# Kernel tuning notes

Measured on AMD Instinct MI355X. Metric: run time of the kernel, lower is better.

Reference implementation:

```python
"""One inference step (prompt group + sample group, same weights) of a YOCO-style hybrid decoder trunk.

Layer pattern (DEPTH=2): layer 0 = RMSNorm -> short gated convolution mixer -> residual, RMSNorm -> SwiGLU -> residual;
layer 1 = RMSNorm -> native sparse attention (compressed / selected / sliding-window branches, sigmoid-gated) -> residual,
RMSNorm -> SwiGLU -> residual; final RMSNorm. The NSA layer reads ONE shared K/V set (all three branches) projected
from the residual stream leaving the last short-conv layer (after its FFN). No positional encoding in attention (NoPE).

Inputs:
  x_prompt (BATCH, SEQ, D_MODEL), x_sample (DEC_BATCH, DEC_SEQ, D_MODEL)
  cache_cmp_kv, cache_slc_kv (N_POOL, PAGE_SIZE, 2, N_KV_HEADS, HEAD_DIM): paged raw K/V rows (k=0, v=1) of the
      compressed and selected branches, N_POOL = DEC_BATCH*N_PAGES + DEC_BATCH*N_PAGES//4
  state_win_kv (DEC_BATCH, min(WINDOW, PAST_LEN), 2, N_KV_HEADS, HEAD_DIM): last window-branch K/V rows
  state_conv (N_A, DEC_BATCH, CONV_W-1, D_CONV): last conv-input rows of each short-conv layer
  page_table (DEC_BATCH, N_PAGES) int32, then the weights.
Returns (y_prompt, y_sample, conv_p, conv_s, cmp_p, cmp_s, slc_p, slc_s, win_p, win_s):
  y_prompt (BATCH, SEQ, D_MODEL); y_sample (DEC_BATCH, DEC_SEQ, D_MODEL)
  conv_p (N_A, BATCH, CONV_W-1, D_CONV); conv_s (N_A, DEC_BATCH, CONV_W-1, D_CONV)
  cmp_p, slc_p (BATCH, SEQ, 2, N_KV_HEADS, HEAD_DIM): new rows; cmp_s, slc_s (DEC_BATCH, DEC_SEQ, 2, N_KV_HEADS, HEAD_DIM)
  win_p (BATCH, min(WINDOW, SEQ), 2, N_KV_HEADS, HEAD_DIM); win_s (DEC_BATCH, min(WINDOW, PAST_LEN+DEC_SEQ), 2, N_KV_HEADS, HEAD_DIM)
"""
import jax, jax.numpy as jnp
from jax import lax

D_MODEL = 1024
BATCH = 2
SEQ = 8192
DEPTH = 2
DEC_BATCH = 128
DEC_SEQ = 8
PAST_LEN = 2048
PAGE_SIZE = 128

N_A = DEPTH // 2
N_B = DEPTH - N_A
D_CONV = D_MODEL
CONV_W = 3
N_HEADS = 16
HEAD_DIM = D_MODEL // N_HEADS
N_KV_HEADS = 4
GROUP = N_HEADS // N_KV_HEADS
CMP_BLK = 32
CMP_STRIDE = 16
CMP_RATIO = CMP_BLK // CMP_STRIDE
CMP_HID = HEAD_DIM
SEL_BLK = 64
TOP_N = 16
WINDOW = 512
Q_BLK = 64
D_FF = ((8 * D_MODEL // 3 + 255) // 256) * 256
RMS_EPS = 1e-6
BIG = 1e9
NEG = -1e30


def rmsnorm(x, w):
    xf = x.astype(jnp.float32)
    y = xf * lax.rsqrt(jnp.mean(xf * xf, axis=-1, keepdims=True) + RMS_EPS)
    return (y * w.astype(jnp.float32)).astype(x.dtype)


def swiglu(x, w_in, w_out):
    g, u = jnp.split(x @ w_in, 2, axis=-1)
    return (jax.nn.silu(g) * u) @ w_out


def short_conv_mixer(xn, w_in, conv_w, w_out, prefix):
    b, c, u = jnp.split(xn @ w_in, 3, axis=-1)
    v = c * u
    vp = jnp.concatenate([prefix.astype(v.dtype), v], axis=1)
    T = v.shape[1]
    conv = conv_w[0] * vp[:, 0:T]
    for j in range(1, CONV_W):
        conv = conv + conv_w[j] * vp[:, j:j + T]
    return (b * conv) @ w_out, vp[:, -(CONV_W - 1):]


def masked_softmax(s, mask):
    s = jnp.where(mask, s, NEG)
    m = jnp.max(s, axis=-1, keepdims=True)
    e = jnp.where(mask, jnp.exp(s - m), 0.0)
    return e / jnp.maximum(jnp.sum(e, axis=-1, keepdims=True), 1e-30)


def shared_kv(h, kv_norm_w, kv_w):
    N, T, _ = h.shape
    return (rmsnorm(h, kv_norm_w) @ kv_w).reshape(N, T, 3, 2, N_KV_HEADS, HEAD_DIM)


def compress(kv, cmp_pe, cmp_w1, cmp_w2):
    N, L = kv.shape[:2]
    kv = jnp.pad(kv, ((0, 0), (0, (-L) % CMP_STRIDE), (0, 0), (0, 0), (0, 0)))
    C = kv.shape[1] // CMP_STRIDE
    NC = C - CMP_RATIO + 1
    chunks = kv.reshape(N, C, CMP_STRIDE, 2, N_KV_HEADS, HEAD_DIM)
    w1 = cmp_w1.reshape(2, CMP_RATIO, CMP_STRIDE, HEAD_DIM, CMP_HID)
    part = jnp.einsum('ncjkgd,krjdh->rnckgh', chunks, w1)
    pre = part[0, :, 0:NC]
    for r in range(1, CMP_RATIO):
        pre = pre + part[r, :, r:r + NC]
    pe_bias = jnp.einsum('kjd,kjdh->kh', cmp_pe, cmp_w1)
    hid = jax.nn.silu(pre + pe_bias[:, None, :])
    out = jnp.einsum('nckgh,khe->nckge', hid, cmp_w2)
    ends = jnp.arange(NC) * CMP_STRIDE + CMP_BLK - 1
    return out, ends


def sel_blocks(kv):
    N, L = kv.shape[:2]
    kv = jnp.pad(kv, ((0, 0), (0, (-L) % SEL_BLK), (0, 0), (0, 0), (0, 0)))
    kv = kv.reshape(N, -1, SEL_BLK, 2, N_KV_HEADS, HEAD_DIM)
    return jnp.moveaxis(kv, 4, 1)


def query_side(xn, w_in):
    N, T, _ = xn.shape
    proj = xn @ w_in
    q = proj[..., :N_HEADS * HEAD_DIM].reshape(N, T, N_KV_HEADS, GROUP, HEAD_DIM) * (HEAD_DIM ** -0.5)
    g = jax.nn.sigmoid(proj[..., N_HEADS * HEAD_DIM:].astype(jnp.float32)).astype(xn.dtype)
    return q, g.reshape(N, T, N_KV_HEADS, GROUP, 3)


def nsa_block(q, g, q_pos, kvc, cmp_end, kvs, kvw, kw_pos):
    N, T = q.shape[:2]
    s_c = jnp.einsum('ntgrd,ncgd->ntgrc', q, kvc[:, :, 0]).astype(jnp.float32)
    mask_c = (cmp_end[None, :] <= q_pos[:, None])[None, :, None, None, :]
    p_c = masked_softmax(s_c, mask_c)
    o_c = jnp.einsum('ntgrc,ncgd->ntgrd', p_c.astype(kvc.dtype), kvc[:, :, 1])
    NC = kvc.shape[1]
    NSEL = kvs.shape[2]
    c_start = jnp.arange(NC) * CMP_STRIDE
    s_start = jnp.arange(NSEL) * SEL_BLK
    overlap = jnp.clip(jnp.minimum(c_start[:, None] + CMP_BLK, s_start[None, :] + SEL_BLK)
                       - jnp.maximum(c_start[:, None], s_start[None, :]), 0, None)
    agg = overlap.astype(jnp.float32) / CMP_STRIDE
    imp = jnp.einsum('ntgrc,cj->ntgj', p_c, agg)
    valid = s_start[None, :] <= q_pos[:, None]
    cur = (q_pos // SEL_BLK)[:, None]
    j = jnp.arange(NSEL)[None, :]
    forced = (j == 0) | (j == cur) | (j == cur - 1)
    score = jnp.where((valid & forced)[None, :, None, :], BIG,
                      jnp.where(valid[None, :, None, :], imp, -BIG))
    _, idx = lax.top_k(score, min(TOP_N, NSEL))
    K = idx.shape[-1]
    n_ix = jnp.arange(N)[:, None, None, None]
    g_ix = jnp.arange(N_KV_HEADS)[None, None, :, None]
    sel = kvs[n_ix, g_ix, idx]
    sel = sel.reshape(N, T, N_KV_HEADS, K * SEL_BLK, 2, HEAD_DIM)
    tok = (idx[..., None] * SEL_BLK + jnp.arange(SEL_BLK)).reshape(N, T, N_KV_HEADS, K * SEL_BLK)
    mask_s = (tok <= q_pos[None, :, None, None])[:, :, :, None, :]
    s_s = jnp.einsum('ntgrd,ntgkd->ntgrk', q, sel[..., 0, :]).astype(jnp.float32)
    p_s = masked_softmax(s_s, mask_s)
    o_s = jnp.einsum('ntgrk,ntgkd->ntgrd', p_s.astype(sel.dtype), sel[..., 1, :])
    s_w = jnp.einsum('ntgrd,nkgd->ntgrk', q, kvw[:, :, 0]).astype(jnp.float32)
    mask_w = ((kw_pos[None, :] <= q_pos[:, None]) & (kw_pos[None, :] >= q_pos[:, None] - WINDOW)
              & (kw_pos[None, :] >= 0))[None, :, None, None, :]
    p_w = masked_softmax(s_w, mask_w)
    o_w = jnp.einsum('ntgrk,nkgd->ntgrd', p_w.astype(kvw.dtype), kvw[:, :, 1])
    return g[..., 0:1] * o_c + g[..., 1:2] * o_s + g[..., 2:3] * o_w


def nsa_prompt(xn, w_in, w_out, ctx):
    kvc, cmp_end, kvs, kvw = ctx
    N, T, _ = xn.shape
    q, g = query_side(xn, w_in)
    nb = T // Q_BLK
    kvw_pad = jnp.pad(kvw, ((0, 0), (WINDOW, 0), (0, 0), (0, 0), (0, 0)))

    def block(args):
        qb, gb, start = args
        q_pos = start + jnp.arange(Q_BLK)
        kw = lax.dynamic_slice_in_dim(kvw_pad, start, WINDOW + Q_BLK, axis=1)
        kw_pos = start - WINDOW + jnp.arange(WINDOW + Q_BLK)
        return nsa_block(qb, gb, q_pos, kvc, cmp_end, kvs, kw, kw_pos)

    def to_blocks(a):
        return a.reshape(N, nb, Q_BLK, *a.shape[2:]).swapaxes(0, 1)

    o = lax.map(block, (to_blocks(q), to_blocks(g), jnp.arange(nb) * Q_BLK))
    o = o.swapaxes(0, 1).reshape(N, T, N_HEADS * HEAD_DIM)
    return o @ w_out


def nsa_sample(xn, w_in, w_out, ctx):
    kvc, cmp_end, kvs, kvw, kw_pos = ctx
    N, T, _ = xn.shape
    q, g = query_side(xn, w_in)

    def step(args):
        qt, gt, pos = args
        return nsa_block(qt[:, None], gt[:, None], pos[None], kvc, cmp_end, kvs, kvw, kw_pos)[:, 0]

    o = lax.map(step, (q.swapaxes(0, 1), g.swapaxes(0, 1), PAST_LEN + jnp.arange(T)))
    o = o.swapaxes(0, 1).reshape(N, T, N_HEADS * HEAD_DIM)
    return o @ w_out


def prompt_kv_side(h, kv_norm_w, kv_w, cmp_pe, cmp_w1, cmp_w2):
    kv = shared_kv(h, kv_norm_w, kv_w)
    kvc, ends = compress(kv[:, :, 0], cmp_pe, cmp_w1, cmp_w2)
    kvs = sel_blocks(kv[:, :, 1])
    kvw = kv[:, :, 2]
    keep = min(WINDOW, h.shape[1])
    return (kvc, ends, kvs, kvw), (kv[:, :, 0], kv[:, :, 1], kvw[:, -keep:])


def sample_kv_side(h, cache_cmp_kv, cache_slc_kv, state_win_kv, page_table, kv_norm_w, kv_w, cmp_pe, cmp_w1, cmp_w2):
    N, T, _ = h.shape
    kv = shared_kv(h, kv_norm_w, kv_w)

    def past(pool):
        return pool[page_table].reshape(N, -1, 2, N_KV_HEADS, HEAD_DIM)

    full_cmp = jnp.concatenate([past(cache_cmp_kv), kv[:, :, 0]], axis=1)
    full_slc = jnp.concatenate([past(cache_slc_kv), kv[:, :, 1]], axis=1)
    kvc, ends = compress(full_cmp, cmp_pe, cmp_w1, cmp_w2)
    kvs = sel_blocks(full_slc)
    win = jnp.concatenate([state_win_kv, kv[:, :, 2]], axis=1)
    w_len = state_win_kv.shape[1]
    kw_pos = PAST_LEN - w_len + jnp.arange(w_len + T)
    keep = min(WINDOW, PAST_LEN + T)
    return (kvc, ends, kvs, win, kw_pos), (kv[:, :, 0], kv[:, :, 1], win[:, -keep:])


def trunk(x, conv_prefix, kv_side, nsa_mixer, norm_w, final_norm_w, a_in_w, a_conv_w, a_out_w,
          b_in_w, b_out_w, ffn_in_w, ffn_out_w):
    h = x
    conv_states = []
    ctx, kv_rows = None, None
    for l in range(DEPTH):
        xn = rmsnorm(h, norm_w[l, 0])
        if l < N_A:
            y, st = short_conv_mixer(xn, a_in_w[l], a_conv_w[l], a_out_w[l], conv_prefix[l])
            conv_states.append(st)
        else:
            if l == N_A:
                ctx, kv_rows = kv_side(h)
            y = nsa_mixer(xn, b_in_w[l - N_A], b_out_w[l - N_A], ctx)
        h = h + y
        h = h + swiglu(rmsnorm(h, norm_w[l, 1]), ffn_in_w[l], ffn_out_w[l])
    return rmsnorm(h, final_norm_w), jnp.stack(conv_states), kv_rows


def setup_inputs(seed: int = 0) -> dict:
    key = jax.random.key(seed)
    ks = jax.random.split(key, 24)
    f32 = jnp.float32

    def nrm(k, shape, scale):
        return jax.random.normal(k, shape, f32) * scale

    n_pages = PAST_LEN // PAGE_SIZE
    n_used = DEC_BATCH * n_pages
    n_pool = n_used + max(1, n_used // 4)
    page_table = jax.random.permutation(ks[0], n_pool)[:n_used].reshape(DEC_BATCH, n_pages).astype(jnp.int32)
    kv_row = (2, N_KV_HEADS, HEAD_DIM)
    qg = N_HEADS * HEAD_DIM + 3 * N_HEADS
    return {
        'x_prompt': nrm(ks[1], (BATCH, SEQ, D_MODEL), 1.0),
        'x_sample': nrm(ks[2], (DEC_BATCH, DEC_SEQ, D_MODEL), 1.0),
        'cache_cmp_kv': nrm(ks[3], (n_pool, PAGE_SIZE) + kv_row, 1.0),
        'cache_slc_kv': nrm(ks[4], (n_pool, PAGE_SIZE) + kv_row, 1.0),
        'state_win_kv': nrm(ks[5], (DEC_BATCH, min(WINDOW, PAST_LEN)) + kv_row, 1.0),
        'state_conv': nrm(ks[6], (N_A, DEC_BATCH, CONV_W - 1, D_CONV), 1.0),
        'page_table': page_table,
        'norm_w': 1.0 + nrm(ks[7], (DEPTH, 2, D_MODEL), 0.02),
        'final_norm_w': 1.0 + nrm(ks[8], (D_MODEL,), 0.02),
        'a_in_w': nrm(ks[9], (N_A, D_MODEL, 3 * D_CONV), D_MODEL ** -0.5),
        'a_conv_w': nrm(ks[10], (N_A, CONV_W, D_CONV), CONV_W ** -0.5),
        'a_out_w': nrm(ks[11], (N_A, D_CONV, D_MODEL), D_CONV ** -0.5),
        'b_in_w': nrm(ks[12], (N_B, D_MODEL, qg), D_MODEL ** -0.5),
        'b_out_w': nrm(ks[13], (N_B, N_HEADS * HEAD_DIM, D_MODEL), (N_HEADS * HEAD_DIM) ** -0.5),
        'kv_norm_w': 1.0 + nrm(ks[14], (D_MODEL,), 0.02),
        'kv_w': nrm(ks[15], (D_MODEL, 3 * 2 * N_KV_HEADS * HEAD_DIM), D_MODEL ** -0.5),
        'cmp_pe': nrm(ks[16], (2, CMP_BLK, HEAD_DIM), 0.1),
        'cmp_w1': nrm(ks[17], (2, CMP_BLK, HEAD_DIM, CMP_HID), (CMP_BLK * HEAD_DIM) ** -0.5),
        'cmp_w2': nrm(ks[18], (2, CMP_HID, HEAD_DIM), CMP_HID ** -0.5),
        'ffn_in_w': nrm(ks[19], (DEPTH, D_MODEL, 2 * D_FF), D_MODEL ** -0.5),
        'ffn_out_w': nrm(ks[20], (DEPTH, D_FF, D_MODEL), D_FF ** -0.5),
    }


def reference(x_prompt, x_sample, cache_cmp_kv, cache_slc_kv, state_win_kv, state_conv, page_table,
              norm_w, final_norm_w, a_in_w, a_conv_w, a_out_w, b_in_w, b_out_w, kv_norm_w, kv_w,
              cmp_pe, cmp_w1, cmp_w2, ffn_in_w, ffn_out_w):
    conv_zero = jnp.zeros((N_A, x_prompt.shape[0], CONV_W - 1, D_CONV), x_prompt.dtype)
    y_prompt, conv_p, kv_rows_p = trunk(
        x_prompt, conv_zero,
        lambda h: prompt_kv_side(h, kv_norm_w, kv_w, cmp_pe, cmp_w1, cmp_w2),
        nsa_prompt, norm_w, final_norm_w, a_in_w, a_conv_w, a_out_w, b_in_w, b_out_w, ffn_in_w, ffn_out_w)
    y_sample, conv_s, kv_rows_s = trunk(
        x_sample, state_conv,
        lambda h: sample_kv_side(h, cache_cmp_kv, cache_slc_kv, state_win_kv, page_table,
                                 kv_norm_w, kv_w, cmp_pe, cmp_w1, cmp_w2),
        nsa_sample, norm_w, final_norm_w, a_in_w, a_conv_w, a_out_w, b_in_w, b_out_w, ffn_in_w, ffn_out_w)
    cmp_p, slc_p, win_p = kv_rows_p
    cmp_s, slc_s, win_s = kv_rows_s
    return (y_prompt, y_sample, conv_p, conv_s, cmp_p, cmp_s, slc_p, slc_s, win_p, win_s)
```

## Files before the change

### kernel.hip

```cpp
#include <hip/hip_runtime.h>
#include <cstdio>
#include <cstdint>
namespace pg8 {
#define PG8_LAS __attribute__((address_space(3)))
typedef unsigned short bf16_t;
typedef short bf16x8 __attribute__((ext_vector_type(8)));
typedef float f32x4 __attribute__((ext_vector_type(4)));
typedef unsigned u32x4 __attribute__((ext_vector_type(4)));
constexpr int BM = 256, BK = 64, HALF = 128, HTB = HALF * BK * 2  , STAGE_BYTES = 8 * HTB, NXCD = 8, WGM = 8;

__host__ __device__ __forceinline__ int lds_byte(int r, int c) { const int st = (r >> 4) * 2 + (c >> 5), rr = r & 15, cc = c & 31, ob = rr * 64 + cc * 2; return st * 1024 + (ob ^ (((ob >> 9) & 1) << 5)); }
__host__ __device__ __forceinline__ void stage_rc(int b, int& R, int& C) { const int st = b / 1024, sb = b % 1024, swz = sb ^ (((sb >> 9) & 1) << 5); R = (st >> 1) * 16 + swz / 64; C = (st & 1) * 32 + (swz % 64) / 2; }
__host__ __device__ __forceinline__ int perm32(int rho) { const int n = rho >> 4, i = rho & 15; return 8 * (i >> 2) + 4 * n + (i & 3); }

struct Unit { int pm, pn; };
struct Gemm { const bf16_t* A; const bf16_t* Bt; int M, N, K; };

struct StaticOrder {
    int nM, nN, nwg, G, c;
    __host__ __device__ void init(int M, int N, int G_, int c_) { nM = M / BM; nN = N / BM; nwg = nM * nN; G = G_; c = c_; }
    __host__ __device__ bool next(int i, Unit& u) const {
        const long L = (long)i * G + c; if (L >= nwg) return false;
        int wgid = (int)L; { const int q = nwg / NXCD, r = nwg % NXCD, xcd = wgid % NXCD, off = wgid / NXCD; wgid = (xcd < r ? xcd * (q + 1) : r * (q + 1) + (xcd - r) * q) + off; }
        const int nig = WGM * nN, gid = wgid / nig, fm = gid * WGM, gsz = (nM - fm) < WGM ? (nM - fm) : WGM;
        u.pm = fm + ((wgid % nig) % gsz); u.pn = (wgid % nig) / gsz; return true;
    }
    __device__ __forceinline__ void a_ready(const Unit&) const {}
    __device__ __forceinline__ void done(const Unit&) const {}
};

__device__ __forceinline__ unsigned cvt_pk_bf16(float lo, float hi) { unsigned r; asm volatile("v_cvt_pk_bf16_f32 %0, %1, %2" : "=v"(r) : "v"(lo), "v"(hi)); return r; }
constexpr int E_MP = 16384;
constexpr float E_EPS = 1e-6f;
__device__ __forceinline__ float row_rstd16(const float* ssqp, int row, int fq) {
    const f32x4 p = *(const f32x4*)(ssqp + (size_t)row * 16 + fq * 4);
    float s = (p[0] + p[1]) + (p[2] + p[3]); s += __shfl_xor(s, 16); s += __shfl_xor(s, 32);
    return __builtin_amdgcn_rsqf(s * (1.0f / 1024.0f) + E_EPS);
}
__device__ __forceinline__ u32x4 pack8(const f32x4 a, const f32x4 b) { u32x4 w; w.x = cvt_pk_bf16(a[0], a[1]); w.y = cvt_pk_bf16(a[2], a[3]); w.z = cvt_pk_bf16(b[0], b[1]); w.w = cvt_pk_bf16(b[2], b[3]); return w; }

struct EpiAin {
    static constexpr bool PERM = true, AFTER_DRAIN = false;
    bf16_t* VB; bf16_t* BB; const float* rstd;
    __device__ __forceinline__ void operator()(const f32x4 (&acc)[2][2][4][2], const Unit& u, int wr, int wc, int fr, int fq) const {
        const int row0 = u.pm * BM + wr * 64 + fr;
        if (u.pn < 8) {
            const int ch = u.pn * 128 + wc * 32 + 8 * fq;
#pragma unroll
            for (int ai = 0; ai < 2; ++ai)
#pragma unroll
                for (int m = 0; m < 4; ++m) { const int row = row0 + ai * HALF + m * 16; const float r = rstd[row], r2 = r * r;
                    const f32x4 v0 = acc[ai][0][m][0] * acc[ai][1][m][0] * r2, v1 = acc[ai][0][m][1] * acc[ai][1][m][1] * r2;
                    *(u32x4*)(VB + (size_t)row * 1024 + ch) = pack8(v0, v1); }
        } else {
            const int ch = (u.pn - 8) * 256 + wc * 32 + 8 * fq;
#pragma unroll
            for (int ai = 0; ai < 2; ++ai)
#pragma unroll
                for (int m = 0; m < 4; ++m) { const int row = row0 + ai * HALF + m * 16; const float r = rstd[row];
#pragma unroll
                    for (int bj = 0; bj < 2; ++bj) *(u32x4*)(BB + (size_t)row * 1024 + ch + bj * HALF) = pack8(acc[ai][bj][m][0] * r, acc[ai][bj][m][1] * r); }
        }
    }
};
struct EpiRes {
    static constexpr bool PERM = true, AFTER_DRAIN = false;
    const float* base_p; const float* base_s; float* H; bf16_t* HB; float* ssqp;
    __device__ __forceinline__ void operator()(const f32x4 (&acc)[2][2][4][2], const Unit& u, int wr, int wc, int fr, int fq) const {
        const int row0 = u.pm * BM + wr * 64 + fr, col0 = u.pn * BM + wc * 32 + 8 * fq;
#pragma unroll
        for (int ai = 0; ai < 2; ++ai)
#pragma unroll
            for (int m = 0; m < 4; ++m) { const int row = row0 + ai * HALF + m * 16;
                const float* b = (row < E_MP ? base_p + (size_t)row * 1024 : base_s + (size_t)(row - E_MP) * 1024) + col0;
                float* h = H + (size_t)row * 1024 + col0; float ss = 0.f;
#pragma unroll
                for (int bj = 0; bj < 2; ++bj) {
                    const f32x4 h0 = *(const f32x4*)(b + bj * HALF) + acc[ai][bj][m][0], h1 = *(const f32x4*)(b + bj * HALF + 4) + acc[ai][bj][m][1];
                    *(f32x4*)(h + bj * HALF) = h0; *(f32x4*)(h + bj * HALF + 4) = h1;
                    if (HB) *(u32x4*)(HB + (size_t)row * 1024 + col0 + bj * HALF) = pack8(h0, h1);
                    ss += (h0[0] * h0[0] + h0[1] * h0[1]) + (h0[2] * h0[2] + h0[3] * h0[3]) + (h1[0] * h1[0] + h1[1] * h1[1]) + (h1[2] * h1[2] + h1[3] * h1[3]); }
                ss += __shfl_xor(ss, 16); ss += __shfl_xor(ss, 32);
                if (fq == 0 && ssqp) ssqp[(size_t)row * 16 + u.pn * 4 + wc] = ss;
                if (m & 1) asm volatile("" ::: "memory"); }
    }
};
struct EpiFfn {
    static constexpr bool PERM = true, AFTER_DRAIN = false;
    bf16_t* ACT; const float* ssqp;
    __device__ __forceinline__ void operator()(const f32x4 (&acc)[2][2][4][2], const Unit& u, int wr, int wc, int fr, int fq) const {
        const int row0 = u.pm * BM + wr * 64 + fr, ch = u.pn * 128 + wc * 32 + 8 * fq;
#pragma unroll
        for (int ai = 0; ai < 2; ++ai)
#pragma unroll
            for (int m = 0; m < 4; ++m) { const int row = row0 + ai * HALF + m * 16; const float r = row_rstd16(ssqp, row, fq);
                f32x4 o[2];
#pragma unroll
                for (int n = 0; n < 2; ++n)
#pragma unroll
                    for (int e = 0; e < 4; ++e) { const float g = acc[ai][0][m][n][e] * r, up = acc[ai][1][m][n][e] * r;
                        o[n][e] = g * up * __builtin_amdgcn_rcpf(1.0f + __builtin_amdgcn_exp2f(g * -1.4426950408889634f)); }
                *(u32x4*)(ACT + (size_t)row * 2816 + ch) = pack8(o[0], o[1]); }
    }
};
struct EpiKvq {
    static constexpr bool PERM = true, AFTER_DRAIN = false;
    bf16_t* KVB; bf16_t* QB; float* GT; const float* ssqp;
    float *cmp_p, *cmp_s, *slc_p, *slc_s, *win_p, *win_s;
    __device__ __forceinline__ void operator()(const f32x4 (&acc)[2][2][4][2], const Unit& u, int wr, int wc, int fr, int fq) const {
        const int row0 = u.pm * BM + wr * 64 + fr, cw = wc * 32 + 8 * fq;
#pragma unroll
        for (int ai = 0; ai < 2; ++ai)
#pragma unroll
            for (int m = 0; m < 4; ++m) { const int row = row0 + ai * HALF + m * 16; const float r = row_rstd16(ssqp, row, fq);
                if (u.pn < 6) {
                    const int br = u.pn >> 1; float* orow = nullptr;
                    if (row < E_MP) { if (br == 0) orow = cmp_p + (size_t)row * 512; else if (br == 1) orow = slc_p + (size_t)row * 512;
                        else { const int t = row & 8191; if (t >= 7680) orow = win_p + ((size_t)(row >> 13) * 512 + (t - 7680)) * 512; } }
                    else { const int rs = row - E_MP; if (br == 0) orow = cmp_s + (size_t)rs * 512; else if (br == 1) orow = slc_s + (size_t)rs * 512;
                        else orow = win_s + ((size_t)(rs >> 3) * 512 + 504 + (rs & 7)) * 512; }
#pragma unroll
                    for (int bj = 0; bj < 2; ++bj) { const int col = u.pn * BM + bj * HALF + cw; const f32x4 a = acc[ai][bj][m][0] * r, b = acc[ai][bj][m][1] * r;
                        *(u32x4*)(KVB + (size_t)row * 1536 + col) = pack8(a, b);
                        if (orow) { *(f32x4*)(orow + (col & 511)) = a; *(f32x4*)(orow + (col & 511) + 4) = b; } }
                } else if (u.pn < 10) {
#pragma unroll
                    for (int bj = 0; bj < 2; ++bj) { const int col = (u.pn - 6) * BM + bj * HALF + cw;
                        *(u32x4*)(QB + (size_t)row * 1024 + col) = pack8(acc[ai][0 + bj][m][0] * r, acc[ai][0 + bj][m][1] * r); }
                } else {
                    if (cw < 48) {
                        f32x4 s0, s1;
#pragma unroll
                        for (int e = 0; e < 4; ++e) { s0[e] = __builtin_amdgcn_rcpf(1.0f + __builtin_amdgcn_exp2f(acc[ai][0][m][0][e] * r * -1.4426950408889634f));
                                                      s1[e] = __builtin_amdgcn_rcpf(1.0f + __builtin_amdgcn_exp2f(acc[ai][0][m][1][e] * r * -1.4426950408889634f)); }
                        *(f32x4*)(GT + (size_t)row * 48 + cw) = s0; *(f32x4*)(GT + (size_t)row * 48 + cw + 4) = s1; }
                }
            }
    }
};
template <class Epi, class Sched, bool ALIGN_EPI = false, bool SP2 = false>
__device__ __forceinline__ void gemm_phase(PG8_LAS unsigned char* lds, const Gemm g, const Sched& S, const Epi& E) {
    const int tid = threadIdx.x, wid = __builtin_amdgcn_readfirstlane(tid >> 6), lane = tid & 63, wr = wid >> 2, wc = wid & 3, fr = lane & 15, fq = lane >> 4;
    const int K = g.K, nt = K / BK;
    unsigned voffA[2], voffB[2];
#pragma unroll
    for (int i = 0; i < 2; ++i) { int R, C; stage_rc(tid * 16 + i * 8192, R, C); const int Rb = Epi::PERM ? ((R & ~31) + perm32(R & 31)) : R;
        voffA[i] = (unsigned)(R * K + C) * 2u; voffB[i] = (unsigned)(Rb * K + C) * 2u; }
    const size_t kstep = (size_t)(BK * 2);
    const size_t hstep = (size_t)HALF * K * 2;
    const size_t tstep = 2 * hstep;
    const unsigned ldsw = (unsigned)wid * 1024u;
    const int aoff = lds_byte(wr * 64 + fr, fq * 8), boff = lds_byte(wc * 32 + fr, fq * 8);
#define PG8_SA(b, h) (((b) * 2 + (h)) * HTB)
#define PG8_SB(b, h) ((4 + (b) * 2 + (h)) * HTB)
#define PG8_STAGE(bufoff, gbase, voff) do { _Pragma("unroll") for (int _i = 0; _i < 2; ++_i) \
        __builtin_amdgcn_global_load_lds((const unsigned*)((const char*)(gbase) + (voff)[_i]), (PG8_LAS unsigned*)(lds + (bufoff) + ldsw + _i * 8192), 16, 0, 0); } while (0)
#define PG8_LDA(dst, b, h) do { _Pragma("unroll") for (int m = 0; m < 4; ++m) _Pragma("unroll") for (int k = 0; k < 2; ++k) dst[m][k] = *(const PG8_LAS bf16x8*)(lds + PG8_SA(b, h) + aoff + m * 2048 + k * 1024); } while (0)
#define PG8_LDB(dst, b, h) do { _Pragma("unroll") for (int n = 0; n < 2; ++n) _Pragma("unroll") for (int k = 0; k < 2; ++k) dst[n][k] = *(const PG8_LAS bf16x8*)(lds + PG8_SB(b, h) + boff + n * 2048 + k * 1024); } while (0)
#define PG8_MMA(ai, bj, At, Bt) do { __builtin_amdgcn_s_setprio(1); _Pragma("unroll") for (int m = 0; m < 4; ++m) _Pragma("unroll") for (int n = 0; n < 2; ++n) _Pragma("unroll") for (int k = 0; k < 2; ++k) \
        acc[ai][bj][m][n] = __builtin_amdgcn_mfma_f32_16x16x32_bf16(Bt[n][k], At[m][k], acc[ai][bj][m][n], 0, 0, 0); __builtin_amdgcn_s_setprio(0); } while (0)
#define PG8_WAIT_V(n) asm volatile("s_waitcnt vmcnt(" #n ")" ::: "memory")
#define PG8_WAIT_L(n) asm volatile("s_waitcnt lgkmcnt(" #n ")" ::: "memory")
#define PG8_BAR __builtin_amdgcn_s_barrier()
#define PG8_SCHED __builtin_amdgcn_sched_barrier(0)
    Unit cur, nxt; int ui = 0;
    if (!S.next(0, cur)) return;
    f32x4 acc[2][2][4][2];
#pragma unroll
    for (int a = 0; a < 2; ++a)
#pragma unroll
        for (int b = 0; b < 2; ++b)
#pragma unroll
            for (int m = 0; m < 4; ++m)
#pragma unroll
                for (int n = 0; n < 2; ++n) acc[a][b][m][n] = (f32x4){0.f, 0.f, 0.f, 0.f};
    bf16x8 At[4][2], B0[2][2], B1[2][2];
    const char* cA = (const char*)g.A + (size_t)cur.pm * tstep; const char* cB = (const char*)g.Bt + (size_t)cur.pn * tstep;
    S.a_ready(cur);
    if constexpr (SP2) {
        PG8_STAGE(PG8_SB(0, 0), cB, voffB); PG8_STAGE(PG8_SB(0, 1), cB + hstep, voffB); PG8_STAGE(PG8_SA(0, 0), cA, voffA); PG8_STAGE(PG8_SA(0, 1), cA + hstep, voffA);
        if (wr == 1) PG8_BAR;
        PG8_WAIT_V(2); PG8_BAR;
        PG8_STAGE(PG8_SB(1, 0), cB + kstep, voffB); PG8_STAGE(PG8_SA(1, 0), cA + kstep, voffA); PG8_STAGE(PG8_SB(1, 1), cB + hstep + kstep, voffB);
        PG8_WAIT_V(6); PG8_BAR;
    } else {
        PG8_STAGE(PG8_SB(0, 0), cB, voffB); PG8_STAGE(PG8_SA(0, 0), cA, voffA); PG8_STAGE(PG8_SB(0, 1), cB + hstep, voffB); PG8_STAGE(PG8_SA(0, 1), cA + hstep, voffA);
        if (wr == 1) PG8_BAR;
        PG8_WAIT_V(4); PG8_BAR;
        PG8_STAGE(PG8_SB(1, 0), cB + kstep, voffB); PG8_STAGE(PG8_SA(1, 0), cA + kstep, voffA); PG8_STAGE(PG8_SB(1, 1), cB + hstep + kstep, voffB);
        PG8_WAIT_V(6); PG8_BAR;
    }
    for (;;) {
        const bool has_next = S.next(ui + 1, nxt);
        const char* nA = has_next ? (const char*)g.A + (size_t)nxt.pm * tstep : cA; const char* nB = has_next ? (const char*)g.Bt + (size_t)nxt.pn * tstep : cB;
        for (int t = 0; t < nt; t += 2) {
            const bool last = (t == nt - 2);
            const char* a1 = cA + (size_t)(t + 1) * kstep;
            const char* a2 = last ? nA : cA + (size_t)(t + 2) * kstep; const char* b2 = last ? nB : cB + (size_t)(t + 2) * kstep;
            const char* a3 = a2 + kstep; const char* b3 = b2 + kstep;
            if (last && has_next) S.a_ready(nxt);
            if constexpr (SP2) {
            PG8_LDB(B0, 0, 0); PG8_LDB(B1, 0, 1); PG8_SCHED; PG8_LDA(At, 0, 0); PG8_STAGE(PG8_SA(1, 1), a1 + hstep, voffA);
            PG8_WAIT_V(8); PG8_WAIT_L(0); PG8_BAR; PG8_MMA(0, 0, At, B0); PG8_MMA(0, 1, At, B1); PG8_BAR; PG8_SCHED;
            PG8_LDA(At, 0, 1); PG8_STAGE(PG8_SB(0, 0), b2, voffB); PG8_STAGE(PG8_SB(0, 1), b2 + hstep, voffB); PG8_STAGE(PG8_SA(0, 0), a2, voffA);
            PG8_WAIT_V(8); PG8_WAIT_L(0); PG8_BAR; PG8_MMA(1, 0, At, B0); PG8_MMA(1, 1, At, B1); PG8_BAR; PG8_SCHED;
            PG8_LDB(B0, 1, 0); PG8_LDB(B1, 1, 1); PG8_SCHED; PG8_LDA(At, 1, 0); PG8_STAGE(PG8_SA(0, 1), a2 + hstep, voffA);
            PG8_WAIT_V(8); PG8_WAIT_L(0); PG8_BAR; PG8_MMA(0, 0, At, B0); PG8_MMA(0, 1, At, B1); PG8_BAR; PG8_SCHED;
            PG8_LDA(At, 1, 1); PG8_STAGE(PG8_SB(1, 0), b3, voffB); PG8_STAGE(PG8_SB(1, 1), b3 + hstep, voffB); PG8_STAGE(PG8_SA(1, 0), a3, voffA);
            PG8_WAIT_V(8); PG8_WAIT_L(0); PG8_BAR; PG8_MMA(1, 0, At, B0); PG8_MMA(1, 1, At, B1); PG8_BAR; PG8_SCHED;
            } else {
            PG8_LDB(B0, 0, 0); PG8_SCHED; PG8_LDA(At, 0, 0); PG8_STAGE(PG8_SA(1, 1), a1 + hstep, voffA);
            PG8_WAIT_L(8); PG8_BAR; PG8_WAIT_L(0); PG8_MMA(0, 0, At, B0); PG8_BAR; PG8_SCHED;
            PG8_LDB(B1, 0, 1); PG8_STAGE(PG8_SB(0, 0), b2, voffB);
            PG8_BAR; PG8_WAIT_L(0); PG8_MMA(0, 1, At, B1); PG8_BAR;
            PG8_LDA(At, 0, 1); PG8_STAGE(PG8_SA(0, 0), a2, voffA);
            PG8_BAR; PG8_WAIT_L(0); PG8_MMA(1, 0, At, B0); PG8_BAR; PG8_SCHED;
            PG8_STAGE(PG8_SB(0, 1), b2 + hstep, voffB);
            PG8_WAIT_V(6); PG8_BAR; PG8_MMA(1, 1, At, B1); PG8_BAR;
            PG8_LDB(B0, 1, 0); PG8_SCHED; PG8_LDA(At, 1, 0); PG8_STAGE(PG8_SA(0, 1), a2 + hstep, voffA);
            PG8_WAIT_L(8); PG8_BAR; PG8_WAIT_L(0); PG8_MMA(0, 0, At, B0); PG8_BAR; PG8_SCHED;
            PG8_LDB(B1, 1, 1); PG8_STAGE(PG8_SB(1, 0), b3, voffB);
            PG8_BAR; PG8_WAIT_L(0); PG8_MMA(0, 1, At, B1); PG8_BAR;
            PG8_LDA(At, 1, 1); PG8_STAGE(PG8_SA(1, 0), a3, voffA);
            PG8_BAR; PG8_WAIT_L(0); PG8_MMA(1, 0, At, B0); PG8_BAR; PG8_SCHED;
            PG8_STAGE(PG8_SB(1, 1), b3 + hstep, voffB);
            PG8_WAIT_V(6); PG8_BAR; PG8_MMA(1, 1, At, B1); PG8_BAR;
            }
        }
        if constexpr (ALIGN_EPI) { if (wr == 0) PG8_BAR; }
        if constexpr (!Epi::AFTER_DRAIN) { E(acc, cur, wr, wc, fr, fq); S.done(cur); }
        if (!has_next) break;
#pragma unroll
        for (int a = 0; a < 2; ++a)
#pragma unroll
            for (int b = 0; b < 2; ++b)
#pragma unroll
                for (int m = 0; m < 4; ++m)
#pragma unroll
                    for (int n = 0; n < 2; ++n) acc[a][b][m][n] = (f32x4){0.f, 0.f, 0.f, 0.f};
        cur = nxt; cA = nA; cB = nB; ++ui;
        if constexpr (ALIGN_EPI) { if (wr == 1) PG8_BAR; }
    }
    PG8_WAIT_V(0);
    if constexpr (!ALIGN_EPI) { if (wr == 0) PG8_BAR; }
    PG8_BAR;
    if constexpr (Epi::AFTER_DRAIN) { E.fused(acc, cur, wr, wc, fr, fq, lds, wid, lane); S.done(cur); }
#undef PG8_SA
#undef PG8_SB
#undef PG8_STAGE
#undef PG8_LDA
#undef PG8_LDB
#undef PG8_MMA
#undef PG8_WAIT_V
#undef PG8_WAIT_L
#undef PG8_BAR
#undef PG8_SCHED
}
}
#ifndef PG8_SP2
#define PG8_SP2 true
#endif
#ifndef PG8_ALIGN
#define PG8_ALIGN true
#endif
constexpr int NWAVES = 8;
constexpr int DM = 1024, TP = 8192, NBP = 2, MP = NBP * TP, NBS = 128, TS = 8, MS = NBS * TS, MT = MP + MS;
constexpr int DFF = 2816, NFF = 2 * DFF, NAIN = 3 * DM, NKVQ = 2816, NKV = 1536, PAST = 2048, NPAGE = 16, PAGE = 128;
constexpr int NCP = 511, NCS = 127;
constexpr float RMS_EPS = 1e-6f;
constexpr float QSCALE = 0.125f * 1.4426950408889634f;
constexpr size_t O_YP = 0, O_YS = O_YP + (size_t)MP * DM, O_CONVP = O_YS + (size_t)MS * DM, O_CONVS = O_CONVP + 2 * 2 * DM, O_CMPP = O_CONVS + (size_t)NBS * 2 * DM,
                 O_CMPS = O_CMPP + (size_t)MP * 512, O_SLCP = O_CMPS + (size_t)MS * 512, O_SLCS = O_SLCP + (size_t)MP * 512, O_WINP = O_SLCS + (size_t)MS * 512,
                 O_WINS = O_WINP + (size_t)NBP * 512 * 512, O_END = O_WINS + (size_t)NBS * 512 * 512;
static_assert(O_END == 69996544, "output size");
constexpr size_t MiB = 1u << 20;
constexpr size_t WS_CTL = 0, CTL_ZERO_BYTES = 1 * MiB;
constexpr size_t WS_WAIN = 2 * MiB, WS_WAOUT = 8 * MiB, WS_WFIN0 = 10 * MiB, WS_WFIN1 = 21 * MiB, WS_WFOUT0 = 32 * MiB, WS_WFOUT1 = 38 * MiB, WS_WKVQ = 44 * MiB, WS_WBOUT = 50 * MiB,
                 WS_W1T = 52 * MiB, WS_W2T = 53 * MiB, WS_PEB = 53 * MiB + 65536, WS_RSTD0 = 54 * MiB, WS_SSQ = 55 * MiB  , WS_GT = 60 * MiB  ,
                 WS_KCP = 64 * MiB  , WS_KCS = 65 * MiB  , WS_SELS = 82 * MiB,
                 WS_XB = 96 * MiB, WS_BB = 132 * MiB, WS_VB = 168 * MiB, WS_Z = 204 * MiB, WS_H = 240 * MiB, WS_HB = 312 * MiB, WS_ACT = 348 * MiB, WS_KVB = 444 * MiB, WS_QB = 496 * MiB, WS_O = 532 * MiB, WS_END = 568 * MiB;
static_assert(WS_XB + (size_t)MT * DM * 2 <= WS_BB && WS_H + (size_t)MT * DM * 4 <= WS_HB && WS_ACT + (size_t)MT * DFF * 2 <= WS_KVB && WS_KVB + (size_t)MT * NKV * 2 <= WS_QB && WS_O + (size_t)MT * DM * 2 <= WS_END, "ws map");
static_assert(WS_SSQ + 4 * (size_t)MT * 16 * 4 <= WS_GT && WS_GT + (size_t)MT * 48 * 4 <= WS_KCP && WS_KCS + (size_t)NBS * 128 * 512 * 2 <= WS_SELS, "ws map 2");
constexpr int CW_TMO = 0, CW_CODE = 1, CW_BAR = 4096;
constexpr int RING_OFF = 0, RING_BYTES = 155648, LDSCTL_OFF = RING_BYTES, MISC_OFF = LDSCTL_OFF + 320, LDS_BYTES = 159744;

#define GAS __attribute__((address_space(1)))
#define LAS __attribute__((address_space(3)))
typedef unsigned short bf16;
typedef unsigned v4u __attribute__((ext_vector_type(4)));
typedef unsigned v2u __attribute__((ext_vector_type(2)));
typedef float f32x4 __attribute__((ext_vector_type(4)));
typedef short bf16x8 __attribute__((ext_vector_type(8)));
typedef GAS unsigned gu32;
#define RLX_AGENT __ATOMIC_RELAXED, __HIP_MEMORY_SCOPE_AGENT
#define LDS_WAIT() asm volatile("s_waitcnt lgkmcnt(0)" ::: "memory")
#define VM_WAIT() asm volatile("s_waitcnt vmcnt(0)" ::: "memory")
__device__ __forceinline__ unsigned f2bf(float f) { unsigned u = __builtin_bit_cast(unsigned, f); return (u + 0x7fffu + ((u >> 16) & 1u)) >> 16; }
__device__ __forceinline__ unsigned pk2(float lo, float hi) { return f2bf(lo) | (f2bf(hi) << 16); }
__device__ __forceinline__ float bf2f(unsigned h) { return __builtin_bit_cast(float, h << 16); }
#define XB_TMO      128
#define XB_XCNT(j)  (256  + 64 * (j))
#define XB_XSUB(j)  (1280 + 64 * (j))
#define XB_XGEN(j)  (2304 + 64 * (j))
#define XB_TOP      3328
#define XB_TOPGEN   3392
#define XCD_BAR_WORDS 3456
#define XB_SPIN_CAP (1u << 18)

__device__ __forceinline__ unsigned xb_ld(unsigned* p)              { return __hip_atomic_load(p, __ATOMIC_RELAXED, __HIP_MEMORY_SCOPE_AGENT); }
__device__ __forceinline__ unsigned xb_add(unsigned* p, unsigned v) { return __hip_atomic_fetch_add(p, v, __ATOMIC_RELAXED, __HIP_MEMORY_SCOPE_AGENT); }
__device__ __forceinline__ unsigned xb_xcc_id() { return (unsigned)__builtin_amdgcn_s_getreg((3 << 11) | 20) & 0xFu; }
#define XB_SPIN(cond, bar) do { unsigned _sp = 0; while (cond) { __builtin_amdgcn_s_sleep(1); \
    if ((++_sp & 255u) == 0u) { if (xb_ld(&(bar)[XB_TMO])) break; if (_sp > XB_SPIN_CAP) { atomicAdd(&(bar)[XB_TMO], 1u); break; } } } } while (0)

struct XcdBarrier {
    unsigned* bar; unsigned x;
    volatile LAS unsigned* st;
};

__device__ __forceinline__ XcdBarrier xcd_barrier_post(unsigned* bar, volatile LAS unsigned* st) {
    XcdBarrier b; b.bar = bar; b.x = xb_xcc_id(); b.st = st;
    if (threadIdx.x == 0) (void)xb_add(&bar[XB_XCNT(b.x)], 1u);
    return b;
}
__device__ __forceinline__ void xcd_barrier_complete(unsigned* bar, unsigned x, unsigned& nloc, unsigned& nx) {
    const unsigned G = gridDim.x * gridDim.y * gridDim.z;
    unsigned sum, cnt, mine, sp = 0u;
    for (;;) {
        sum = 0u; cnt = 0u; mine = 0u;
#pragma unroll
        for (unsigned j = 0; j < 16; ++j) { const unsigned c = xb_ld(&bar[XB_XCNT(j)]); sum += c; cnt += (c > 0u) ? 1u : 0u; mine = (j == x) ? c : mine; }
        if (sum == G) break;
        __builtin_amdgcn_s_sleep(1);
        if ((++sp & 255u) == 0u) { if (xb_ld(&bar[XB_TMO])) break; if (sp > XB_SPIN_CAP) { atomicAdd(&bar[XB_TMO], 1u); break; } }
    }
    nloc = mine > 0u ? mine : 1u; nx = cnt > 0u ? cnt : 1u;
}

__device__ __forceinline__ void xcd_barrier(const XcdBarrier& b) {
    asm volatile("s_waitcnt vmcnt(0)" ::: "memory");
    __syncthreads();
    if (threadIdx.x == 0) {
        unsigned* bar = b.bar;
        __builtin_amdgcn_s_waitcnt(0);
        unsigned nloc = b.st[0], nx = b.st[1];
        if (nloc == 0u) { xcd_barrier_complete(bar, b.x, nloc, nx); b.st[0] = nloc; b.st[1] = nx; }
        const unsigned old = xb_add(&bar[XB_XSUB(b.x)], 1u);
        const unsigned gen = old / nloc;
        if (old + 1u == (gen + 1u) * nloc) {
            __builtin_amdgcn_fence(__ATOMIC_RELEASE, "agent");
            asm volatile("s_waitcnt vmcnt(0)" ::: "memory");
            const unsigned og = xb_add(&bar[XB_TOP], 1u);
            const unsigned tg = og / nx;
            if (og + 1u == (tg + 1u) * nx) xb_add(&bar[XB_TOPGEN], 1u);
            else XB_SPIN(xb_ld(&bar[XB_TOPGEN]) == tg, bar);
            __builtin_amdgcn_fence(__ATOMIC_ACQUIRE, "agent");
            xb_add(&bar[XB_XGEN(b.x)], 1u);
            asm volatile("s_waitcnt vmcnt(0)" ::: "memory");
        } else {
            XB_SPIN(xb_ld(&bar[XB_XGEN(b.x)]) == gen, bar);
            __builtin_amdgcn_fence(__ATOMIC_ACQUIRE, "agent");
            asm volatile("s_waitcnt vmcnt(0)" ::: "memory");
        }
    }
    __syncthreads();
}

struct Args { const float* in[21]; float* out; unsigned char* ws; int ph_lo, ph_hi; };
struct Frame {
    LAS unsigned char* lds; volatile LAS unsigned* MISC; gu32* ctl;
    int tid, lane, wave, vcu, G;
};
__device__ __forceinline__ float wave_sum(float v) {
#pragma unroll
    for (int o = 1; o < 64; o <<= 1) v += __shfl_xor(v, o);
    return v;
}
__device__ __forceinline__ void tr_item(const float* src, int ldsrc, int scol, int nvalid, const float* kscale, float cscale, bf16* dst, int K, int n0, int k0, LAS float* scr, int lane) {
#pragma unroll 8
    for (int i = 0; i < 32; ++i) { const int kk = 2 * i + (lane >> 5), c = lane & 31;
        float v = 0.f; if (c < nvalid) { v = src[(size_t)(k0 + kk) * ldsrc + scol + c] * cscale; if (kscale) v *= kscale[k0 + kk]; }
        scr[kk * 33 + c] = v; }
    LDS_WAIT(); asm volatile("" ::: "memory");
    const int c = lane & 7;
#pragma unroll
    for (int j = 0; j < 4; ++j) { const int n = (lane >> 3) + 8 * j; const LAS float* s = scr + (8 * c) * 33 + n;
        v4u o; o.x = pk2(s[0 * 33], s[1 * 33]); o.y = pk2(s[2 * 33], s[3 * 33]); o.z = pk2(s[4 * 33], s[5 * 33]); o.w = pk2(s[6 * 33], s[7 * 33]);
        *(GAS v4u*)(dst + (size_t)(n0 + n) * K + k0 + 8 * c) = o; }
    LDS_WAIT(); asm volatile("" ::: "memory");
}
enum { I_XP = 0, I_XS, I_CCMP, I_CSLC, I_SWIN, I_SCONV, I_PT, I_NORMW, I_FNORMW, I_AIN, I_ACONV, I_AOUT, I_BIN, I_BOUT, I_KVNORM, I_KVW, I_PE, I_W1, I_W2, I_FIN, I_FOUT };

__device__ __forceinline__ void p0_prologue(Frame& F, const Args& A) {
    unsigned char* ws = A.ws;
    LAS float* scr = (LAS float*)(F.lds + RING_OFF + F.wave * 16384);
    const int gw = F.vcu * NWAVES + F.wave, NGW = F.G * NWAVES;
    const float* normw = A.in[I_NORMW];
    constexpr int IT_AIN = (NAIN / 32) * (DM / 64), IT_SQ = (DM / 32) * (DM / 64), IT_FIN = (NFF / 32) * (DM / 64), IT_FOUT = (DM / 32) * (DFF / 64), IT_KVQ = (NKVQ / 32) * (DM / 64),
                  IT_W1 = 2 * (64 / 32) * (2048 / 64), IT_W2 = 2 * 2;
    constexpr int NITEMS = IT_AIN + 2 * IT_SQ + 2 * IT_FIN + 2 * IT_FOUT + IT_KVQ + IT_W1 + IT_W2;
    for (int it = gw; it < NITEMS; it += NGW) {
        int r = it;
        if (r < IT_AIN) { const int ng = r / 16, kb = r % 16, n0 = ng * 32, pn = n0 >> 8, w = n0 & 255;
            const int scol = pn < 8 ? (w < 128 ? 1024 + pn * 128 + w : 2048 + pn * 128 + (w - 128)) : (pn - 8) * 256 + w;
            tr_item(A.in[I_AIN], NAIN, scol, 32, normw, 1.f, (bf16*)(ws + WS_WAIN), DM, n0, kb * 64, scr, F.lane); continue; } r -= IT_AIN;
        if (r < IT_SQ) { const int ng = r / 16, kb = r % 16; tr_item(A.in[I_AOUT], DM, ng * 32, 32, nullptr, 1.f, (bf16*)(ws + WS_WAOUT), DM, ng * 32, kb * 64, scr, F.lane); continue; } r -= IT_SQ;
        if (r < IT_SQ) { const int ng = r / 16, kb = r % 16; tr_item(A.in[I_BOUT], DM, ng * 32, 32, nullptr, 1.f, (bf16*)(ws + WS_WBOUT), DM, ng * 32, kb * 64, scr, F.lane); continue; } r -= IT_SQ;
        if (r < 2 * IT_FIN) { const int l = r / IT_FIN, q = r % IT_FIN, ng = q / 16, kb = q % 16, n0 = ng * 32, pn = n0 >> 8, w = n0 & 255;
            const int scol = w < 128 ? pn * 128 + w : DFF + pn * 128 + (w - 128);
            tr_item(A.in[I_FIN] + (size_t)l * DM * NFF, NFF, scol, 32, normw + (l * 2 + 1) * DM, 1.f, (bf16*)(ws + (l ? WS_WFIN1 : WS_WFIN0)), DM, n0, kb * 64, scr, F.lane); continue; } r -= 2 * IT_FIN;
        if (r < 2 * IT_FOUT) { const int l = r / IT_FOUT, q = r % IT_FOUT, ng = q / 44, kb = q % 44;
            tr_item(A.in[I_FOUT] + (size_t)l * DFF * DM, DM, ng * 32, 32, nullptr, 1.f, (bf16*)(ws + (l ? WS_WFOUT1 : WS_WFOUT0)), DFF, ng * 32, kb * 64, scr, F.lane); continue; } r -= 2 * IT_FOUT;
        if (r < IT_KVQ) { const int ng = r / 16, kb = r % 16, n0 = ng * 32; bf16* dst = (bf16*)(ws + WS_WKVQ);
            if (n0 < NKV) tr_item(A.in[I_KVW], NKV, n0, 32, A.in[I_KVNORM], 1.f, dst, DM, n0, kb * 64, scr, F.lane);
            else if (n0 < NKV + 1024) tr_item(A.in[I_BIN], 1072, n0 - NKV, 32, normw + 2 * DM, QSCALE, dst, DM, n0, kb * 64, scr, F.lane);
            else { const int g0 = n0 - (NKV + 1024); const int nv = g0 >= 48 ? 0 : (48 - g0 < 32 ? 48 - g0 : 32);
                tr_item(A.in[I_BIN], 1072, 1024 + (nv ? g0 : 0), nv, normw + 2 * DM, 1.f, dst, DM, n0, kb * 64, scr, F.lane); }
            continue; } r -= IT_KVQ;
        if (r < IT_W1) { const int k = r / 64, q = r % 64, ng = q / 32, kb = q % 32;
            tr_item(A.in[I_W1] + (size_t)k * 2048 * 64, 64, ng * 32, 32, nullptr, 1.f, (bf16*)(ws + WS_W1T) + (size_t)k * 64 * 2048, 2048, ng * 32, kb * 64, scr, F.lane); continue; } r -= IT_W1;
        { const int k = r / 2, ng = r % 2;
            tr_item(A.in[I_W2] + (size_t)k * 64 * 64, 64, ng * 32, 32, nullptr, 1.f, (bf16*)(ws + WS_W2T) + (size_t)k * 64 * 64, 64, ng * 32, 0, scr, F.lane); }
    }
    for (int o = gw; o < 128; o += NGW) { const int k = o >> 6, h = o & 63; const float* pe = A.in[I_PE] + (size_t)k * 2048; const float* w1 = A.in[I_W1] + (size_t)k * 2048 * 64 + h;
        float s = 0.f; for (int i = F.lane; i < 2048; i += 64) s += pe[i] * w1[(size_t)i * 64];
        s = wave_sum(s); if (F.lane == 0) ((float*)(ws + WS_PEB))[o] = s; }
    for (int m = gw; m < MT; m += NGW) {
        const float* xrow = m < MP ? A.in[I_XP] + (size_t)m * DM : A.in[I_XS] + (size_t)(m - MP) * DM;
        const GAS f32x4* xr = (const GAS f32x4*)xrow + F.lane; f32x4 v[4]; float s = 0.f;
#pragma unroll
        for (int j = 0; j < 4; ++j) { v[j] = xr[64 * j]; s += (v[j].x * v[j].x + v[j].y * v[j].y) + (v[j].z * v[j].z + v[j].w * v[j].w); }
        s = wave_sum(s);
        GAS v2u* o8 = (GAS v2u*)((bf16*)(ws + WS_XB) + (size_t)m * DM) + F.lane;
#pragma unroll
        for (int j = 0; j < 4; ++j) { v2u w; w.x = pk2(v[j].x, v[j].y); w.y = pk2(v[j].z, v[j].w); o8[64 * j] = w; }
        if (F.lane == 0) ((float*)(ws + WS_RSTD0))[m] = __builtin_amdgcn_rsqf(s * (1.0f / DM) + RMS_EPS);
    }
    { const GAS f32x4* src = (const GAS f32x4*)A.in[I_SWIN]; GAS f32x4* dst = (GAS f32x4*)(A.out + O_WINS);
      const size_t per = (size_t)504 * 128, total = (size_t)NBS * per; const size_t gt = (size_t)F.vcu * 512 + F.tid, GT_ = (size_t)F.G * 512;
      for (size_t i = gt; i < total; i += GT_) { const size_t n = i / per, rem = i % per; dst[n * (512 * 128) + rem] = src[n * (512 * 128) + 8 * 128 + rem]; } }
}
__device__ __forceinline__ void p2_conv(Frame& F, const Args& A) {
    unsigned char* ws = A.ws; const bf16* VB = (const bf16*)(ws + WS_VB); const bf16* BB = (const bf16*)(ws + WS_BB); bf16* Z = (bf16*)(ws + WS_Z);
    const float* cw = A.in[I_ACONV]; const float* sc = A.in[I_SCONV];
    const size_t gt = (size_t)F.vcu * 512 + F.tid, GT_ = (size_t)F.G * 512, total = (size_t)MT * 128;
    for (size_t i = gt; i < total; i += GT_) {
        const int row = (int)(i >> 7), c8 = (int)(i & 127) * 8; int t, tlen; const float* pre = nullptr;
        if (row < MP) { t = row & (TP - 1); tlen = TP; } else { const int rs = row - MP; t = rs & 7; tlen = TS; pre = sc + (size_t)(rs >> 3) * 2 * DM; }
        const v4u vb = *(const GAS v4u*)(BB + (size_t)row * DM + c8), v2 = *(const GAS v4u*)(VB + (size_t)row * DM + c8);
        float f1[8], f0[8];
        if (t >= 1) { const v4u q = *(const GAS v4u*)(VB + (size_t)(row - 1) * DM + c8);
#pragma unroll
            for (int e = 0; e < 4; ++e) { f1[2 * e] = bf2f(q[e] & 0xffffu); f1[2 * e + 1] = bf2f(q[e] >> 16); } }
        else {
#pragma unroll
            for (int e = 0; e < 8; ++e) f1[e] = pre ? pre[DM + c8 + e] : 0.f; }
        if (t >= 2) { const v4u q = *(const GAS v4u*)(VB + (size_t)(row - 2) * DM + c8);
#pragma unroll
            for (int e = 0; e < 4; ++e) { f0[2 * e] = bf2f(q[e] & 0xffffu); f0[2 * e + 1] = bf2f(q[e] >> 16); } }
        else {
#pragma unroll
            for (int e = 0; e < 8; ++e) f0[e] = pre ? pre[(size_t)t * DM + c8 + e] : 0.f; }
        float z[8], vv[8];
#pragma unroll
        for (int e = 0; e < 4; ++e) { vv[2 * e] = bf2f(v2[e] & 0xffffu); vv[2 * e + 1] = bf2f(v2[e] >> 16); }
#pragma unroll
        for (int e = 0; e < 8; ++e) { const float b = bf2f((vb[e >> 1] >> ((e & 1) * 16)) & 0xffffu);
            z[e] = b * (cw[c8 + e] * f0[e] + cw[DM + c8 + e] * f1[e] + cw[2 * DM + c8 + e] * vv[e]); }
        v4u o; o.x = pk2(z[0], z[1]); o.y = pk2(z[2], z[3]); o.z = pk2(z[4], z[5]); o.w = pk2(z[6], z[7]);
        *(GAS v4u*)(Z + (size_t)row * DM + c8) = o;
        if (t >= tlen - 2) { float* dst = row < MP ? A.out + O_CONVP + ((size_t)(row >> 13) * 2 + (t - (tlen - 2))) * DM + c8
                                                  : A.out + O_CONVS + ((size_t)((row - MP) >> 3) * 2 + (t - (tlen - 2))) * DM + c8;
#pragma unroll
            for (int e = 0; e < 8; ++e) dst[e] = vv[e]; }
    }
}
__device__ __forceinline__ void p_final(Frame& F, const Args& A) {
    const float* H = (const float*)(A.ws + WS_H); const GAS f32x4* fw = (const GAS f32x4*)A.in[I_FNORMW] + F.lane;
    const int gw = F.vcu * NWAVES + F.wave, NGW = F.G * NWAVES;
    f32x4 w[4];
#pragma unroll
    for (int j = 0; j < 4; ++j) w[j] = fw[64 * j];
    for (int m = gw; m < MT; m += NGW) {
        const GAS f32x4* xr = (const GAS f32x4*)(H + (size_t)m * DM) + F.lane; f32x4 v[4]; float s = 0.f;
#pragma unroll
        for (int j = 0; j < 4; ++j) { v[j] = xr[64 * j]; s += (v[j].x * v[j].x + v[j].y * v[j].y) + (v[j].z * v[j].z + v[j].w * v[j].w); }
        const float r = __builtin_amdgcn_rsqf(wave_sum(s) * (1.0f / DM) + RMS_EPS);
        GAS f32x4* o = (GAS f32x4*)(A.out + (m < MP ? O_YP + (size_t)m * DM : O_YS + (size_t)(m - MP) * DM)) + F.lane;
#pragma unroll
        for (int j = 0; j < 4; ++j) o[64 * j] = v[j] * r * w[j];
    }
}
__device__ __forceinline__ void p_zero16(Frame& F, void* p, size_t bytes) {
    GAS v4u* d = (GAS v4u*)p; const size_t n = bytes / 16, gt = (size_t)F.vcu * 512 + F.tid, GT_ = (size_t)F.G * 512;
    for (size_t i = gt; i < n; i += GT_) d[i] = (v4u){0u, 0u, 0u, 0u};
}
constexpr int P7_IMG = 0, P7_IMG_BYTES = 144 * 512, P7_HID = P7_IMG_BYTES, P7_HID_STRIDE = 144;
constexpr int P7_UNITS_P = NBP * 64 * 2, P7_UNITS_S = NBS * NPAGE * 2, P7_UNITS = P7_UNITS_P + P7_UNITS_S;
__device__ __forceinline__ int p7_swz(int pos_l, int g, int dchunk) { return pos_l * 512 + g * 128 + ((dchunk ^ ((pos_l >> 4) & 3) ^ ((g >> 1) << 2)) << 4); }
__device__ __forceinline__ void p7_compress(Frame& F, const Args& A) {
    unsigned char* ws = A.ws; LAS unsigned char* img = F.lds + RING_OFF + P7_IMG; LAS unsigned char* hidp = F.lds + RING_OFF + P7_HID; LAS float* red = (LAS float*)img;
    const bf16* W1T = (const bf16*)(ws + WS_W1T); const bf16* W2T = (const bf16*)(ws + WS_W2T); const float* PEB = (const float*)(ws + WS_PEB);
    const bf16* KVB = (const bf16*)(ws + WS_KVB); const int* ptab = (const int*)A.in[I_PT]; const float* cache = A.in[I_CCMP];
    const int lane = F.lane, w = F.wave, tid = F.tid, l15 = lane & 15, lq = lane >> 4;
    for (int u = F.vcu; u < P7_UNITS; u += F.G) {
        const bool isp = u < P7_UNITS_P; int seq, seg, k;
        if (isp) { seq = u >> 7; seg = (u >> 1) & 63; k = u & 1; } else { const int v = u - P7_UNITS_P; seq = v >> 5; seg = (v >> 1) & 15; k = v & 1; }
        const int pos0 = seg * 128, plimit = isp ? TP : PAST, ntok = (isp ? seg == 63 : seg == 15) ? 7 : 8;
        if (isp) {
            v4u r[9];
#pragma unroll
            for (int i = 0; i < 9; ++i) { const int c = tid + i * 512, pos_l = c >> 5, g = (c >> 3) & 3, dc = c & 7, pos = pos0 + pos_l;
                r[i] = (v4u){0u, 0u, 0u, 0u}; if (pos < plimit) r[i] = *(const GAS v4u*)(KVB + ((size_t)seq * TP + pos) * NKV + k * 256 + g * 64 + dc * 8); }
#pragma unroll
            for (int i = 0; i < 9; ++i) { const int c = tid + i * 512, pos_l = c >> 5, g = (c >> 3) & 3, dc = c & 7; *(LAS v4u*)(img + p7_swz(pos_l, g, dc)) = r[i]; }
        } else {
            const int pgA = ptab[seq * NPAGE + seg], pgB = seg < 15 ? ptab[seq * NPAGE + seg + 1] : 0;
            f32x4 ra[9], rb[9];
#pragma unroll
            for (int i = 0; i < 9; ++i) { const int c = tid + i * 512, pos_l = c >> 5, g = (c >> 3) & 3, dc = c & 7, pos = pos0 + pos_l;
                ra[i] = (f32x4){0.f, 0.f, 0.f, 0.f}; rb[i] = ra[i];
                if (pos < plimit) { const float* s = cache + ((size_t)(pos_l < 128 ? pgA : pgB) * PAGE + (pos_l & 127)) * 512 + k * 256 + g * 64 + dc * 8; ra[i] = *(const GAS f32x4*)s; rb[i] = *(const GAS f32x4*)(s + 4); } }
#pragma unroll
            for (int i = 0; i < 9; ++i) { const int c = tid + i * 512, pos_l = c >> 5, g = (c >> 3) & 3, dc = c & 7;
                v4u o; o.x = pg8::cvt_pk_bf16(ra[i][0], ra[i][1]); o.y = pg8::cvt_pk_bf16(ra[i][2], ra[i][3]); o.z = pg8::cvt_pk_bf16(rb[i][0], rb[i][1]); o.w = pg8::cvt_pk_bf16(rb[i][2], rb[i][3]);
                *(LAS v4u*)(img + p7_swz(pos_l, g, dc)) = o; }
        }
        __syncthreads();
        f32x4 acc[2][4];
#pragma unroll
        for (int a = 0; a < 2; ++a)
#pragma unroll
            for (int b = 0; b < 4; ++b) acc[a][b] = (f32x4){0.f, 0.f, 0.f, 0.f};
#pragma unroll 2
        for (int kl = 0; kl < 8; ++kl) { const int ks = 8 * w + kl, j = ks >> 1, dh = ks & 1;
            bf16x8 bfr[4], afr[2];
#pragma unroll
            for (int nt = 0; nt < 4; ++nt) bfr[nt] = *(const GAS bf16x8*)(W1T + ((size_t)(k * 64 + nt * 16 + l15)) * 2048 + ks * 32 + lq * 8);
#pragma unroll
            for (int mt = 0; mt < 2; ++mt) { const int tok = mt * 4 + (l15 >> 2), g = l15 & 3, pos_l = 16 * tok + j; afr[mt] = *(const LAS bf16x8*)(img + p7_swz(pos_l, g, dh * 4 + lq)); }
#pragma unroll
            for (int mt = 0; mt < 2; ++mt)
#pragma unroll
                for (int nt = 0; nt < 4; ++nt) acc[mt][nt] = __builtin_amdgcn_mfma_f32_16x16x32_bf16(afr[mt], bfr[nt], acc[mt][nt], 0, 0, 0);
        }
        __syncthreads();
#pragma unroll
        for (int mt = 0; mt < 2; ++mt)
#pragma unroll
            for (int nt = 0; nt < 4; ++nt)
#pragma unroll
                for (int rg = 0; rg < 4; ++rg) red[(w * 32 + mt * 16 + 4 * lq + rg) * 64 + nt * 16 + l15] = acc[mt][nt][rg];
        __syncthreads();
        { const int row = tid >> 4, col = (tid & 15) * 4; f32x4 s = *(const LAS f32x4*)(red + row * 64 + col);
#pragma unroll
            for (int ww = 1; ww < 8; ++ww) s += *(const LAS f32x4*)(red + (ww * 32 + row) * 64 + col);
            const f32x4 pb = *(const GAS f32x4*)(PEB + k * 64 + col); float h[4];
#pragma unroll
            for (int e = 0; e < 4; ++e) { const float x = s[e] + pb[e]; h[e] = x * __builtin_amdgcn_rcpf(1.0f + __builtin_amdgcn_exp2f(x * -1.4426950408889634f)); }
            v2u o; o.x = pg8::cvt_pk_bf16(h[0], h[1]); o.y = pg8::cvt_pk_bf16(h[2], h[3]); *(LAS v2u*)(hidp + row * P7_HID_STRIDE + col * 2) = o; }
        __syncthreads();
        { const int mt = w >> 2, nt = w & 3; f32x4 a2 = (f32x4){0.f, 0.f, 0.f, 0.f};
#pragma unroll
            for (int k2 = 0; k2 < 2; ++k2) { const bf16x8 af = *(const LAS bf16x8*)(hidp + (mt * 16 + l15) * P7_HID_STRIDE + k2 * 64 + lq * 16);
                const bf16x8 bf = *(const GAS bf16x8*)(W2T + ((size_t)(k * 64 + nt * 16 + l15)) * 64 + k2 * 32 + lq * 8);
                a2 = __builtin_amdgcn_mfma_f32_16x16x32_bf16(af, bf, a2, 0, 0, 0); }
            const int tok = mt * 4 + lq; bf16* kc = isp ? (bf16*)(ws + WS_KCP) + (((size_t)seq * 512 + seg * 8 + tok) * 2 + k) * 256 : (bf16*)(ws + WS_KCS) + (((size_t)seq * 128 + seg * 8 + tok) * 2 + k) * 256;
#pragma unroll
            for (int rg = 0; rg < 4; ++rg) kc[rg * 64 + nt * 16 + l15] = (bf16)(tok < ntok ? f2bf(a2[rg]) : 0u); }
        __syncthreads();
    }
}
#define P7_BODY p7_compress(F, args);
constexpr int KT_STRIDE = 144, VT_STRIDE = 160;
constexpr float S_NEG = -1.0e30f, M_INIT = -1000.0f, RESC_THR = 8.0f;
typedef short s16x4 __attribute__((ext_vector_type(4)));
struct AttState { float m[2], l[2]; f32x4 o[2][4]; };
__device__ __forceinline__ void att_init(AttState& st) {
#pragma unroll
    for (int c = 0; c < 2; ++c) { st.m[c] = M_INIT; st.l[c] = 0.f;
#pragma unroll
        for (int d = 0; d < 4; ++d) st.o[c][d] = (f32x4){0.f, 0.f, 0.f, 0.f}; }
}
__device__ __forceinline__ s16x4 tr_read(const LAS unsigned char* p) { return __builtin_bit_cast(s16x4, __builtin_amdgcn_ds_read_tr16_b64_v4i16((LAS s16x4*)p)); }
template <int NKT, int MODE>
__device__ __forceinline__ void wave_block(const LAS unsigned char* kt, const LAS unsigned char* vt, const bf16x8 (&qf)[2][2], AttState& st, const float (&bias)[2], const bool (&act)[2],
                                           bool boundary, const int (&lo)[2], const int (&hi)[2], int lane, LAS float* imp_row0, int imp_blk0, int imp_stride) {
    const int l15 = lane & 15, lq = lane >> 4;
    if (!act[0] && !act[1]) return;
    bf16x8 kf[NKT][2];
#pragma unroll
    for (int t = 0; t < NKT; ++t)
#pragma unroll
        for (int ks = 0; ks < 2; ++ks) kf[t][ks] = *(const LAS bf16x8*)(kt + (t * 16 + l15) * KT_STRIDE + ks * 64 + lq * 16);
    bf16x8 pfr[2][NKT / 2];
#pragma unroll
    for (int c = 0; c < 2; ++c) {
        if (!act[c]) continue;
        const float c0 = bias[c] - st.m[c];
        f32x4 s[NKT];
#pragma unroll
        for (int t = 0; t < NKT; ++t) { s[t] = (f32x4){c0, c0, c0, c0};
            s[t] = __builtin_amdgcn_mfma_f32_16x16x32_bf16(kf[t][0], qf[c][0], s[t], 0, 0, 0);
            s[t] = __builtin_amdgcn_mfma_f32_16x16x32_bf16(kf[t][1], qf[c][1], s[t], 0, 0, 0); }
        if (boundary) { const int l2 = lo[c] - 4 * lq, h2 = hi[c] - 4 * lq;
#pragma unroll
            for (int t = 0; t < NKT; ++t)
#pragma unroll
                for (int r = 0; r < 4; ++r) { const int kk = t * 16 + r; if (kk < l2 || kk > h2) s[t][r] = S_NEG; } }
        float mx = s[0][0];
#pragma unroll
        for (int t = 0; t < NKT; ++t)
#pragma unroll
            for (int r = 0; r < 4; ++r) mx = fmaxf(mx, s[t][r]);
        mx = fmaxf(mx, __shfl_xor(mx, 16)); mx = fmaxf(mx, __shfl_xor(mx, 32));
        if (MODE == 1) {
            const float dl = fmaxf(mx, 0.f), f = __builtin_amdgcn_exp2f(-dl); st.m[c] += dl; float a = 0.f;
#pragma unroll
            for (int t = 0; t < NKT; ++t)
#pragma unroll
                for (int r = 0; r < 4; ++r) a += __builtin_amdgcn_exp2f(s[t][r] - dl);
            st.l[c] = st.l[c] * f + a;
            continue;
        }
        if (MODE == 0) {
            if (__any(mx > RESC_THR)) {
                const float dl = fmaxf(mx, 0.f), f = __builtin_amdgcn_exp2f(-dl); st.m[c] += dl; st.l[c] *= f;
#pragma unroll
                for (int t = 0; t < NKT; ++t) s[t] = s[t] - dl;
#pragma unroll
                for (int r = 0; r < 4; ++r) { const float fr = __shfl(f, 4 * lq + r);
#pragma unroll
                    for (int dt = 0; dt < 4; ++dt) st.o[c][dt][r] *= fr; }
            }
        }
        float a = 0.f;
#pragma unroll
        for (int t = 0; t < NKT; ++t)
#pragma unroll
            for (int r = 0; r < 4; ++r) { s[t][r] = __builtin_amdgcn_exp2f(s[t][r]); a += s[t][r]; }
        if (MODE == 0) st.l[c] += a;
        if (MODE == 2) {
            const float li = st.l[c];
#pragma unroll
            for (int t = 0; t < NKT; ++t) { s[t] = s[t] * li;
                float ia = 2.f * (s[t][0] + s[t][1] + s[t][2]) + s[t][3], ib = s[t][3];
                ia += __shfl_xor(ia, 1); ia += __shfl_xor(ia, 2); ib += __shfl_xor(ib, 1); ib += __shfl_xor(ib, 2);
                if ((l15 & 3) == 0) { LAS float* ir = imp_row0 + (c * 4 + (l15 >> 2)) * imp_stride + imp_blk0 + 4 * t + lq; atomicAdd((float*)ir, ia); atomicAdd((float*)(ir + 1), ib); } }
        }
#pragma unroll
        for (int G = 0; G < NKT / 2; ++G) {
            v4u pw; pw.x = pg8::cvt_pk_bf16(s[2 * G][0], s[2 * G][1]); pw.y = pg8::cvt_pk_bf16(s[2 * G][2], s[2 * G][3]); pw.z = pg8::cvt_pk_bf16(s[2 * G + 1][0], s[2 * G + 1][1]); pw.w = pg8::cvt_pk_bf16(s[2 * G + 1][2], s[2 * G + 1][3]);
            pfr[c][G] = __builtin_bit_cast(bf16x8, pw); }
    }
    if (MODE == 1) return;
    asm volatile("" ::: "memory");
    const LAS unsigned char* vb = vt + (4 * lq + (l15 >> 2)) * VT_STRIDE + (l15 & 3) * 8;
#pragma unroll
    for (int G = 0; G < NKT / 2; ++G) {
        bf16x8 vf[4];
#pragma unroll
        for (int dt = 0; dt < 4; ++dt) { const s16x4 a = tr_read(vb + (32 * G) * VT_STRIDE + dt * 32), b = tr_read(vb + (32 * G + 16) * VT_STRIDE + dt * 32);
            vf[dt] = (bf16x8){a[0], a[1], a[2], a[3], b[0], b[1], b[2], b[3]}; }
#pragma unroll
        for (int c = 0; c < 2; ++c) { if (!act[c]) continue;
#pragma unroll
            for (int dt = 0; dt < 4; ++dt) st.o[c][dt] = __builtin_amdgcn_mfma_f32_16x16x32_bf16(pfr[c][G], vf[dt], st.o[c][dt], 0, 0, 0); }
        asm volatile("" ::: "memory");
    }
}
__device__ __forceinline__ void att_finish(const AttState& st, int c, int lane, float (&linv)[4]) {
    float l = st.l[c]; l += __shfl_xor(l, 16); l += __shfl_xor(l, 32);
    const float li = 1.0f / fmaxf(l, 1e-30f);
#pragma unroll
    for (int r = 0; r < 4; ++r) linv[r] = __shfl(li, 4 * (lane >> 4) + r);
}
__device__ __forceinline__ void select_blocks(float v0, float v1, int cur, int lane, unsigned long long& sel0, unsigned long long& sel1) {
    const unsigned k0 = __float_as_uint(v0), k1 = __float_as_uint(v1);
    const bool e0 = lane >= 1 && lane <= cur - 2, e1 = (lane + 64) <= cur - 2;
    const int nforced = cur >= 2 ? 3 : cur + 1, need = 16 - nforced, nelig = cur - 2 > 0 ? cur - 2 : 0;
    unsigned long long s0 = 1ull, s1 = 0ull;
    if (cur < 64) s0 |= 1ull << cur; else s1 |= 1ull << (cur - 64);
    if (cur >= 1) { if (cur - 1 < 64) s0 |= 1ull << (cur - 1); else s1 |= 1ull << (cur - 65); }
    if (nelig <= need) { s0 |= __ballot(e0); s1 |= __ballot(e1); }
    else {
        unsigned T = 0u;
        for (int bit = 30; bit >= 0; --bit) { const unsigned cand = T | (1u << bit);
            const int cnt = __popcll(__ballot(e0 && k0 >= cand)) + __popcll(__ballot(e1 && k1 >= cand));
            if (cnt >= need) T = cand; }
        const unsigned long long g0 = __ballot(e0 && k0 > T), g1 = __ballot(e1 && k1 > T);
        unsigned long long q0 = __ballot(e0 && k0 == T), q1 = __ballot(e1 && k1 == T);
        int rem = need - (__popcll(g0) + __popcll(g1));
        s0 |= g0; s1 |= g1;
        while (rem > 0 && (q0 | q1)) { if (q0) { const unsigned long long b = q0 & (~q0 + 1ull); s0 |= b; q0 ^= b; } else { const unsigned long long b = q1 & (~q1 + 1ull); s1 |= b; q1 ^= b; } --rem; }
    }
    sel0 = s0; sel1 = s1;
}

__device__ __forceinline__ unsigned pick4(const unsigned (&a)[4], int i) { return i == 0 ? a[0] : i == 1 ? a[1] : i == 2 ? a[2] : a[3]; }
constexpr int P8_KT = 0, P8_VT = 2 * 64 * KT_STRIDE, P8_IMP = P8_VT + 2 * 64 * VT_STRIDE, P8_SELB = P8_IMP + 64 * 132 * 4, P8_OT = P8_SELB + 64 * 16, P8_END = P8_OT + 8 * 8192;
static_assert(P8_END <= RING_BYTES, "attention LDS");
__device__ __forceinline__ void p8_load(const bf16* kbase, const bf16* vbase, size_t row_stride, int tid, v4u& kr, v4u& vr) {
    asm volatile("" : "+v"(tid));
    const int row = tid >> 3, ch = tid & 7; kr = *(const GAS v4u*)(kbase + (size_t)row * row_stride + ch * 8); vr = *(const GAS v4u*)(vbase + (size_t)row * row_stride + ch * 8); }
__device__ __forceinline__ void p8_store(LAS unsigned char* kt, LAS unsigned char* vt, int tid, const v4u& kr, const v4u& vr) {
    asm volatile("" : "+v"(tid));
    const int row = tid >> 3, ch = tid & 7; *(LAS v4u*)(kt + row * KT_STRIDE + ch * 16) = kr; *(LAS v4u*)(vt + row * VT_STRIDE + ch * 16) = vr; }

__device__ __forceinline__ void p8_prompt_unit(Frame& F, const Args& A, int b, int qb, int g) {
    unsigned char* ws = A.ws; const bf16* KVB = (const bf16*)(ws + WS_KVB); const bf16* QB = (const bf16*)(ws + WS_QB); const bf16* KCP = (const bf16*)(ws + WS_KCP);
    const float* GT = (const float*)(ws + WS_GT); bf16* O = (bf16*)(ws + WS_O);
    LAS unsigned char* L = F.lds + RING_OFF; LAS float* IMP = (LAS float*)(L + P8_IMP); LAS unsigned* SELB = (LAS unsigned*)(L + P8_SELB);
    const int lane = F.lane, w = F.wave, tid = F.tid, l15 = lane & 15, lq = lane >> 4;
    const size_t rowbase = (size_t)b * TP + (size_t)qb * 64;
    bf16x8 qf[2][2];
#pragma unroll
    for (int c = 0; c < 2; ++c)
#pragma unroll
        for (int ks = 0; ks < 2; ++ks) qf[c][ks] = *(const GAS bf16x8*)(QB + (rowbase + 8 * w + 4 * c + (l15 >> 2)) * DM + g * 256 + (l15 & 3) * 64 + ks * 32 + lq * 8);
    int tl[2]; tl[0] = 8 * w + (l15 >> 2); tl[1] = tl[0] + 4;
    for (int i = lane; i < 8 * 132; i += 64) IMP[w * 8 * 132 + i] = 0.f;
    LAS float* OT = (LAS float*)(L + P8_OT) + w * 2048 + lane;
    AttState st; v4u kr, vr; const float zb[2] = {0.f, 0.f}; const bool on[2] = {true, true};
    auto combine = [&](int br) {
#pragma unroll
        for (int c = 0; c < 2; ++c) { float linv[4]; if (br == 0) {
#pragma unroll
                for (int r = 0; r < 4; ++r) linv[r] = 1.f; } else att_finish(st, c, lane, linv);
#pragma unroll
            for (int r = 0; r < 4; ++r) { const float gt = GT[(rowbase + 8 * w + 4 * c + lq) * 48 + g * 12 + r * 3 + br] * linv[r];
#pragma unroll
                for (int d = 0; d < 4; ++d) { LAS float* p = OT + ((c * 4 + d) * 4 + r) * 64; const float v = gt * st.o[c][d][r]; *p = br == 0 ? v : *p + v; } } }
    };
    const int ncv = 4 * qb + 3, ncb = (ncv + 63) >> 6;
    const bf16* kc0 = KCP + (size_t)b * 512 * 512 + g * 64;
    int clo[2] = {0, 0}, chi[2];
    att_init(st);
    for (int pass = 0; pass < 2; ++pass) {
        if (pass == 1) {
#pragma unroll
            for (int c = 0; c < 2; ++c) { float l = st.l[c]; l += __shfl_xor(l, 16); l += __shfl_xor(l, 32); st.l[c] = 1.0f / fmaxf(l, 1e-30f); } }
        __syncthreads();
        p8_load(kc0, kc0 + 256, 512, tid, kr, vr); p8_store(L + P8_KT, L + P8_VT, tid, kr, vr);
        __syncthreads();
        for (int blk = 0; blk < ncb; ++blk) {
            const int buf = blk & 1;
            if (blk + 1 < ncb) p8_load(kc0 + (size_t)(blk + 1) * 64 * 512, kc0 + (size_t)(blk + 1) * 64 * 512 + 256, 512, tid, kr, vr);
#pragma unroll
            for (int c = 0; c < 2; ++c) chi[c] = ((qb * 64 + tl[c] - 31) >> 4) - 64 * blk;
            if (pass == 0) wave_block<4, 1>(L + P8_KT + buf * 64 * KT_STRIDE, L + P8_VT + buf * 64 * VT_STRIDE, qf, st, zb, on, true, clo, chi, lane, nullptr, 0, 0);
            else           wave_block<4, 2>(L + P8_KT + buf * 64 * KT_STRIDE, L + P8_VT + buf * 64 * VT_STRIDE, qf, st, zb, on, true, clo, chi, lane, IMP + w * 8 * 132, blk * 16, 132);
            if (blk + 1 < ncb) p8_store(L + P8_KT + (buf ^ 1) * 64 * KT_STRIDE, L + P8_VT + (buf ^ 1) * 64 * VT_STRIDE, tid, kr, vr);
            __syncthreads();
        }
    }
    combine(0);
    LDS_WAIT();
    for (int t8 = 0; t8 < 8; ++t8) { const LAS float* ir = IMP + (w * 8 + t8) * 132; unsigned long long s0, s1;
        select_blocks(ir[lane], ir[lane + 64], qb, lane, s0, s1);
        if (lane == 0) { LAS unsigned* sb = SELB + (w * 8 + t8) * 4; sb[0] = (unsigned)s0; sb[1] = (unsigned)(s0 >> 32); sb[2] = (unsigned)s1; sb[3] = (unsigned)(s1 >> 32); } }
    LDS_WAIT();
    unsigned mysel[2][4], usel[2][4];
#pragma unroll
    for (int c = 0; c < 2; ++c)
#pragma unroll
        for (int i = 0; i < 4; ++i) { mysel[c][i] = SELB[tl[c] * 4 + i];
            usel[c][i] = __builtin_amdgcn_readfirstlane(SELB[(8 * w + 4 * c + 0) * 4 + i] | SELB[(8 * w + 4 * c + 1) * 4 + i] | SELB[(8 * w + 4 * c + 2) * 4 + i] | SELB[(8 * w + 4 * c + 3) * 4 + i]); }
    {
        att_init(st);
        const bf16* k0 = KVB + (size_t)b * TP * NKV + 512 + g * 64; int lo2[2] = {0, 0}, hi2[2] = {tl[0], tl[1]};
        __syncthreads();
        p8_load(k0, k0 + 256, NKV, tid, kr, vr); p8_store(L + P8_KT, L + P8_VT, tid, kr, vr);
        __syncthreads();
        for (int jb = 0; jb <= qb; ++jb) {
            const int buf = jb & 1;
            if (jb < qb) p8_load(k0 + (size_t)(jb + 1) * 64 * NKV, k0 + (size_t)(jb + 1) * 64 * NKV + 256, NKV, tid, kr, vr);
            float bias[2]; bool act[2];
#pragma unroll
            for (int c = 0; c < 2; ++c) { bias[c] = ((pick4(mysel[c], jb >> 5) >> (jb & 31)) & 1u) ? 0.f : S_NEG; act[c] = ((pick4(usel[c], jb >> 5) >> (jb & 31)) & 1u) != 0u; }
            wave_block<4, 0>(L + P8_KT + buf * 64 * KT_STRIDE, L + P8_VT + buf * 64 * VT_STRIDE, qf, st, bias, act, jb == qb, lo2, hi2, lane, nullptr, 0, 0);
            if (jb < qb) p8_store(L + P8_KT + (buf ^ 1) * 64 * KT_STRIDE, L + P8_VT + (buf ^ 1) * 64 * VT_STRIDE, tid, kr, vr);
            __syncthreads();
        }
        combine(1);
    }
    {
        att_init(st);
        const int jb0 = qb >= 8 ? qb - 8 : 0;
        const bf16* k0 = KVB + (size_t)b * TP * NKV + 1024 + g * 64;
        __syncthreads();
        p8_load(k0 + (size_t)jb0 * 64 * NKV, k0 + (size_t)jb0 * 64 * NKV + 256, NKV, tid, kr, vr); p8_store(L + P8_KT, L + P8_VT, tid, kr, vr);
        __syncthreads();
        for (int jb = jb0; jb <= qb; ++jb) {
            const int buf = (jb - jb0) & 1;
            if (jb < qb) p8_load(k0 + (size_t)(jb + 1) * 64 * NKV, k0 + (size_t)(jb + 1) * 64 * NKV + 256, NKV, tid, kr, vr);
            int lo2[2], hi2[2]; const bool low = (qb >= 8 && jb == qb - 8), top = (jb == qb);
#pragma unroll
            for (int c = 0; c < 2; ++c) { lo2[c] = low ? tl[c] : 0; hi2[c] = top ? tl[c] : 63; }
            wave_block<4, 0>(L + P8_KT + buf * 64 * KT_STRIDE, L + P8_VT + buf * 64 * VT_STRIDE, qf, st, zb, on, low || top, lo2, hi2, lane, nullptr, 0, 0);
            if (jb < qb) p8_store(L + P8_KT + (buf ^ 1) * 64 * KT_STRIDE, L + P8_VT + (buf ^ 1) * 64 * VT_STRIDE, tid, kr, vr);
            __syncthreads();
        }
        combine(2);
    }
#pragma unroll
    for (int c = 0; c < 2; ++c)
#pragma unroll
        for (int r = 0; r < 4; ++r)
#pragma unroll
            for (int d = 0; d < 4; ++d) O[(rowbase + 8 * w + 4 * c + lq) * DM + g * 256 + r * 64 + d * 16 + l15] = (bf16)f2bf(OT[((c * 4 + d) * 4 + r) * 64]);
}

constexpr int P8S_WAVE = 11008, P8S_KT = 0, P8S_VT = 32 * KT_STRIDE, P8S_IMP = P8S_VT + 32 * VT_STRIDE, P8S_OL = 8 * P8S_WAVE, P8S_ML = P8S_OL + 8 * 8192, P8S_END = P8S_ML + 8 * 256;
static_assert(P8S_IMP + 8 * 40 * 4 <= P8S_WAVE && P8S_END <= RING_BYTES, "sample attention LDS");
struct P8sRegs { f32x4 k[8], v[8]; };
__device__ __forceinline__ void p8s_load_f32(P8sRegs& R, const float* kp, const float* vp, int lane) {
    asm volatile("" : "+v"(lane)); const int r0 = lane >> 4, ch = lane & 15;
#pragma unroll
    for (int i = 0; i < 8; ++i) { R.k[i] = *(const GAS f32x4*)(kp + (size_t)(4 * i + r0) * 512 + ch * 4); R.v[i] = *(const GAS f32x4*)(vp + (size_t)(4 * i + r0) * 512 + ch * 4); }
}
__device__ __forceinline__ void p8s_store_f32(const P8sRegs& R, LAS unsigned char* kt, LAS unsigned char* vt, int lane) {
    asm volatile("" : "+v"(lane)); const int r0 = lane >> 4, ch = lane & 15;
#pragma unroll
    for (int i = 0; i < 8; ++i) { v2u a, b; a.x = pg8::cvt_pk_bf16(R.k[i][0], R.k[i][1]); a.y = pg8::cvt_pk_bf16(R.k[i][2], R.k[i][3]); b.x = pg8::cvt_pk_bf16(R.v[i][0], R.v[i][1]); b.y = pg8::cvt_pk_bf16(R.v[i][2], R.v[i][3]);
        *(LAS v2u*)(kt + (4 * i + r0) * KT_STRIDE + ch * 8) = a; *(LAS v2u*)(vt + (4 * i + r0) * VT_STRIDE + ch * 8) = b; }
}
__device__ __forceinline__ void p8s_stage_bf16(const bf16* kp, const bf16* vp, size_t stride, int nrows, LAS unsigned char* kt, LAS unsigned char* vt, int lane) {
    asm volatile("" : "+v"(lane));
    v4u rk[4], rv[4]; const int r0 = lane >> 3, ch = lane & 7;
#pragma unroll
    for (int i = 0; i < 4; ++i) { const int row = 8 * i + r0; rk[i] = (v4u){0u, 0u, 0u, 0u}; rv[i] = rk[i];
        if (row < nrows) { rk[i] = *(const GAS v4u*)(kp + (size_t)row * stride + ch * 8); rv[i] = *(const GAS v4u*)(vp + (size_t)row * stride + ch * 8); } }
#pragma unroll
    for (int i = 0; i < 4; ++i) { const int row = 8 * i + r0; *(LAS v4u*)(kt + row * KT_STRIDE + ch * 16) = rk[i]; *(LAS v4u*)(vt + row * VT_STRIDE + ch * 16) = rv[i]; }
}
__device__ __forceinline__ void p8_sample_pair(Frame& F, const Args& A, int u, bool valid) {
    unsigned char* ws = A.ws; const bf16* KVB = (const bf16*)(ws + WS_KVB); const bf16* QB = (const bf16*)(ws + WS_QB); const bf16* KCS = (const bf16*)(ws + WS_KCS);
    const float* GT = (const float*)(ws + WS_GT); bf16* O = (bf16*)(ws + WS_O); const int* ptab = (const int*)A.in[I_PT];
    const int n = u >> 2, g = u & 3, sp = F.wave & 3, q0 = F.wave & 4;
    LAS unsigned char* L = F.lds + RING_OFF + F.wave * P8S_WAVE; LAS unsigned char* kt = L + P8S_KT; LAS unsigned char* vt = L + P8S_VT; LAS float* IMP = (LAS float*)(L + P8S_IMP);
    LAS float* OL = (LAS float*)(F.lds + RING_OFF + P8S_OL); LAS float* ML = (LAS float*)(F.lds + RING_OFF + P8S_ML);
    const int lane = F.lane, l15 = lane & 15, lq = lane >> 4;
    const size_t rowbase = (size_t)MP + (size_t)n * TS;
    bf16x8 qf[2][2];
#pragma unroll
    for (int c = 0; c < 2; ++c)
#pragma unroll
        for (int ks = 0; ks < 2; ++ks) qf[c][ks] = *(const GAS bf16x8*)(QB + (rowbase + 4 * c + (l15 >> 2)) * DM + g * 256 + (l15 & 3) * 64 + ks * 32 + lq * 8);
    int tl[2]; tl[0] = l15 >> 2; tl[1] = tl[0] + 4;
    for (int i = lane; i < 8 * 40; i += 64) IMP[i] = 0.f;
    AttState st; const float zb[2] = {0.f, 0.f}; const bool on[2] = {true, true};
    f32x4 fin[2];
    auto publish = [&]() {
#pragma unroll
        for (int c = 0; c < 2; ++c) { float l = st.l[c]; l += __shfl_xor(l, 16); l += __shfl_xor(l, 32);
            if (lq == 0) { ML[((F.wave * 2 + c) * 16 + l15) * 2] = st.m[c]; ML[((F.wave * 2 + c) * 16 + l15) * 2 + 1] = l; }
#pragma unroll
            for (int d = 0; d < 4; ++d)
#pragma unroll
                for (int r = 0; r < 4; ++r) OL[(F.wave * 32 + (c * 4 + d) * 4 + r) * 64 + lane] = st.o[c][d][r]; }
    };
    auto merge = [&](int br) {
#pragma unroll
        for (int k = 0; k < 2; ++k) { const int p = 2 * sp + k, c = p >> 2, d = p & 3;
#pragma unroll
            for (int r = 0; r < 4; ++r) { const int qrow = 4 * lq + r; float mi[4], li[4], M = -3.0e38f;
#pragma unroll
                for (int i = 0; i < 4; ++i) { mi[i] = ML[(((q0 + i) * 2 + c) * 16 + qrow) * 2]; li[i] = ML[(((q0 + i) * 2 + c) * 16 + qrow) * 2 + 1]; M = fmaxf(M, mi[i]); }
                float Ls = 0.f, Os = 0.f;
#pragma unroll
                for (int i = 0; i < 4; ++i) { const float wgt = __builtin_amdgcn_exp2f(mi[i] - M); Ls += wgt * li[i]; Os += wgt * OL[((q0 + i) * 32 + (c * 4 + d) * 4 + r) * 64 + lane]; }
                const float gt = GT[(rowbase + 4 * c + lq) * 48 + g * 12 + r * 3 + br];
                fin[k][r] += gt * Os / fmaxf(Ls, 1e-30f); } }
    };
#define WSYNC() do { LDS_WAIT(); asm volatile("" ::: "memory"); } while (0)
    if (valid) {
    const bf16* kc0 = KCS + (size_t)n * 128 * 512 + g * 64;
    int clo[2] = {0, 0}, chi[2];
    att_init(st);
    for (int pass = 0; pass < 2; ++pass) {
        if (pass == 1) {
#pragma unroll
            for (int c = 0; c < 2; ++c) { float l = st.l[c]; l += __shfl_xor(l, 16); l += __shfl_xor(l, 32); st.l[c] = 1.0f / fmaxf(l, 1e-30f); } }
        for (int hb = 0; hb < 4; ++hb) {
            WSYNC(); p8s_stage_bf16(kc0 + (size_t)hb * 32 * 512, kc0 + (size_t)hb * 32 * 512 + 256, 512, 32, kt, vt, lane); WSYNC();
            chi[0] = 126 - 32 * hb; chi[1] = chi[0];
            if (pass == 0) wave_block<2, 1>(kt, vt, qf, st, zb, on, hb == 3, clo, chi, lane, nullptr, 0, 0);
            else           wave_block<2, 2>(kt, vt, qf, st, zb, on, hb == 3, clo, chi, lane, IMP, hb * 8, 40);
        }
    }
#pragma unroll
    for (int c = 0; c < 2; ++c)
#pragma unroll
        for (int d = 0; d < 4; ++d)
#pragma unroll
            for (int r = 0; r < 4; ++r) OL[(F.wave * 32 + (c * 4 + d) * 4 + r) * 64 + lane] = st.o[c][d][r];
    WSYNC();
#pragma unroll
    for (int k = 0; k < 2; ++k) { const int p = 2 * sp + k, c = p >> 2, d = p & 3;
#pragma unroll
        for (int r = 0; r < 4; ++r) fin[k][r] = GT[(rowbase + 4 * c + lq) * 48 + g * 12 + r * 3 + 0] * OL[(F.wave * 32 + (c * 4 + d) * 4 + r) * 64 + lane]; }
    }
    unsigned mysel[2][2] = {{0u, 0u}, {0u, 0u}};
    if (valid) {
    WSYNC();
    unsigned selw[8][2];
#pragma unroll
    for (int t8 = 0; t8 < 8; ++t8) { unsigned long long s0, s1; const float v0 = lane < 33 ? IMP[t8 * 40 + lane] : 0.f; select_blocks(v0, 0.f, 32, lane, s0, s1); selw[t8][0] = (unsigned)s0; selw[t8][1] = (unsigned)(s0 >> 32); }
#pragma unroll
    for (int c = 0; c < 2; ++c)
#pragma unroll
        for (int i = 0; i < 2; ++i) { const int tt = l15 >> 2; const unsigned a0 = selw[4 * c + 0][i], a1 = selw[4 * c + 1][i], a2 = selw[4 * c + 2][i], a3 = selw[4 * c + 3][i];
            mysel[c][i] = tt == 0 ? a0 : tt == 1 ? a1 : tt == 2 ? a2 : a3; }
    }
    __syncthreads();
    if (valid) {
        att_init(st);
        const float* cache = A.in[I_CSLC]; int lo2[2] = {0, 0}, hi2[2] = {tl[0], tl[1]};
        P8sRegs R;
        { const int pg = ptab[n * NPAGE + (sp >> 2)]; const float* kp = cache + ((size_t)pg * PAGE + (sp & 3) * 32) * 512 + g * 64; p8s_load_f32(R, kp, kp + 256, lane); }
        for (int hb = sp; hb < 64; hb += 4) {
            WSYNC(); p8s_store_f32(R, kt, vt, lane);
            if (hb + 4 < 64) { const int h2 = hb + 4, pg = ptab[n * NPAGE + (h2 >> 2)]; const float* kp = cache + ((size_t)pg * PAGE + (h2 & 3) * 32) * 512 + g * 64; p8s_load_f32(R, kp, kp + 256, lane); }
            WSYNC();
            const int jb = hb >> 1; float bias[2];
#pragma unroll
            for (int c = 0; c < 2; ++c) bias[c] = (((jb < 32 ? mysel[c][0] : mysel[c][1]) >> (jb & 31)) & 1u) ? 0.f : S_NEG;
            wave_block<2, 0>(kt, vt, qf, st, bias, on, false, lo2, hi2, lane, nullptr, 0, 0);
        }
        if (sp == 0) {
            WSYNC(); { const bf16* kp = KVB + rowbase * NKV + 512 + g * 64; p8s_stage_bf16(kp, kp + 256, NKV, 8, kt, vt, lane); } WSYNC();
            wave_block<2, 0>(kt, vt, qf, st, zb, on, true, lo2, hi2, lane, nullptr, 0, 0);
        }
        publish();
    }
    __syncthreads();
    if (valid) merge(1);
    __syncthreads();
    if (valid) {
        att_init(st);
        const float* sw = A.in[I_SWIN] + (size_t)n * 512 * 512 + g * 64;
        P8sRegs R;
        p8s_load_f32(R, sw + (size_t)sp * 32 * 512, sw + (size_t)sp * 32 * 512 + 256, lane);
        for (int hb = sp; hb < 16; hb += 4) {
            WSYNC(); p8s_store_f32(R, kt, vt, lane);
            if (hb + 4 < 16) p8s_load_f32(R, sw + (size_t)(hb + 4) * 32 * 512, sw + (size_t)(hb + 4) * 32 * 512 + 256, lane);
            WSYNC();
            int lo2[2], hi2[2];
#pragma unroll
            for (int c = 0; c < 2; ++c) { lo2[c] = tl[c] - 32 * hb; hi2[c] = 512 + tl[c] - 32 * hb; }
            wave_block<2, 0>(kt, vt, qf, st, zb, on, hb == 0, lo2, hi2, lane, nullptr, 0, 0);
        }
        if (sp == 0) {
            WSYNC(); { const bf16* kp = KVB + rowbase * NKV + 1024 + g * 64; p8s_stage_bf16(kp, kp + 256, NKV, 8, kt, vt, lane); } WSYNC();
            int lo2[2], hi2[2];
#pragma unroll
            for (int c = 0; c < 2; ++c) { lo2[c] = tl[c] - 512; hi2[c] = tl[c]; }
            wave_block<2, 0>(kt, vt, qf, st, zb, on, true, lo2, hi2, lane, nullptr, 0, 0);
        }
        publish();
    }
    __syncthreads();
    if (valid) { merge(2);
#pragma unroll
        for (int k = 0; k < 2; ++k) { const int p = 2 * sp + k, c = p >> 2, d = p & 3;
#pragma unroll
            for (int r = 0; r < 4; ++r) O[(rowbase + 4 * c + lq) * DM + g * 256 + r * 64 + d * 16 + l15] = (bf16)f2bf(fin[k][r]); } }
    __syncthreads();
#undef WSYNC
}
__device__ __forceinline__ void p8_attention(Frame& F, const Args& A) {
    for (int ub = 2 * F.vcu; ub < NBS * 4; ub += 2 * F.G) { const int u = ub + (F.wave >> 2); p8_sample_pair(F, A, u < NBS * 4 ? u : 0, u < NBS * 4); }
    __syncthreads();
    for (int u = F.vcu; u < NBP * 128 * 4; u += F.G) { const int qb = 127 - (u >> 3), b = (u >> 2) & 1, g = u & 3; p8_prompt_unit(F, A, b, qb, g); }
}
#define P8_BODY p8_attention(F, args);
constexpr int N_PHASES = 14;
__global__ void __launch_bounds__(NWAVES * 64, 2) yoco_fwd(Args args) {
    extern __shared__ __attribute__((aligned(16))) unsigned char lds[];
    Frame F;
    F.lds = (LAS unsigned char*)lds; F.MISC = (volatile LAS unsigned*)(F.lds + MISC_OFF);
    F.tid = threadIdx.x; F.lane = F.tid & 63; F.wave = __builtin_amdgcn_readfirstlane(F.tid >> 6);
    F.G = gridDim.x; { const int bx = blockIdx.x; F.vcu = (F.G % 8 == 0) ? (bx % 8) * (F.G / 8) + bx / 8 : bx; }
    unsigned char* ws = args.ws;
    F.ctl = (gu32*)(ws + WS_CTL);
    for (int u = F.tid; u < (LDS_BYTES - LDSCTL_OFF) / 4; u += NWAVES * 64) ((LAS unsigned*)(F.lds + LDSCTL_OFF))[u] = 0u;
    __syncthreads();
    const int lo = args.ph_lo, hi = args.ph_hi;
    const bool multi = (hi - lo) > 1;
    XcdBarrier bar; bar.bar = (unsigned*)(F.ctl + CW_BAR); bar.x = 0; bar.st = nullptr;
    if (multi) bar = xcd_barrier_post((unsigned*)(F.ctl + CW_BAR), F.MISC + 8);
#define IN(k) (lo <= (k) && (k) < hi)
#define SEAM(k) do { if (IN(k) && IN((k) + 1)) xcd_barrier(bar); } while (0)
    bf16* const XB = (bf16*)(ws + WS_XB); bf16* const BBp = (bf16*)(ws + WS_BB); bf16* const VBp = (bf16*)(ws + WS_VB); bf16* const Zp = (bf16*)(ws + WS_Z);
    float* const Hp = (float*)(ws + WS_H); bf16* const HBp = (bf16*)(ws + WS_HB); bf16* const ACTp = (bf16*)(ws + WS_ACT); bf16* const KVBp = (bf16*)(ws + WS_KVB);
    bf16* const QBp = (bf16*)(ws + WS_QB); bf16* const Op = (bf16*)(ws + WS_O); float* const GTp = (float*)(ws + WS_GT);
    float* const SSQ = (float*)(ws + WS_SSQ); constexpr size_t SSQ_STRIDE = (size_t)MT * 16;
    const int c = (int)blockIdx.x;

    if (IN(0)) { p0_prologue(F, args); }
    SEAM(0);
    if (IN(1)) { pg8::Gemm g{XB, (const bf16*)(ws + WS_WAIN), MT, NAIN, DM}; pg8::StaticOrder S; S.init(MT, NAIN, F.G, c);
        pg8::EpiAin E{VBp, BBp, (const float*)(ws + WS_RSTD0)};
        pg8::gemm_phase<pg8::EpiAin, pg8::StaticOrder, PG8_ALIGN, PG8_SP2>(F.lds + RING_OFF, g, S, E); }
    SEAM(1);
    if (IN(2)) { p2_conv(F, args); }
    SEAM(2);
    if (IN(3)) { pg8::Gemm g{Zp, (const bf16*)(ws + WS_WAOUT), MT, DM, DM}; pg8::StaticOrder S; S.init(MT, DM, F.G, c);
        pg8::EpiRes E{args.in[I_XP], args.in[I_XS], Hp, HBp, SSQ + 0 * SSQ_STRIDE};
        pg8::gemm_phase<pg8::EpiRes, pg8::StaticOrder, PG8_ALIGN, PG8_SP2>(F.lds + RING_OFF, g, S, E); }
    SEAM(3);
    if (IN(4)) { pg8::Gemm g{HBp, (const bf16*)(ws + WS_WFIN0), MT, NFF, DM}; pg8::StaticOrder S; S.init(MT, NFF, F.G, c);
        pg8::EpiFfn E{ACTp, SSQ + 0 * SSQ_STRIDE};
        pg8::gemm_phase<pg8::EpiFfn, pg8::StaticOrder, PG8_ALIGN, PG8_SP2>(F.lds + RING_OFF, g, S, E); }
    SEAM(4);
    if (IN(5)) { pg8::Gemm g{ACTp, (const bf16*)(ws + WS_WFOUT0), MT, DM, DFF}; pg8::StaticOrder S; S.init(MT, DM, F.G, c);
        pg8::EpiRes E{Hp, Hp + (size_t)MP * DM, Hp, HBp, SSQ + 1 * SSQ_STRIDE};
        pg8::gemm_phase<pg8::EpiRes, pg8::StaticOrder, PG8_ALIGN, PG8_SP2>(F.lds + RING_OFF, g, S, E); }
    SEAM(5);
    if (IN(6)) { pg8::Gemm g{HBp, (const bf16*)(ws + WS_WKVQ), MT, NKVQ, DM}; pg8::StaticOrder S; S.init(MT, NKVQ, F.G, c);
        pg8::EpiKvq E{KVBp, QBp, GTp, SSQ + 1 * SSQ_STRIDE, args.out + O_CMPP, args.out + O_CMPS, args.out + O_SLCP, args.out + O_SLCS, args.out + O_WINP, args.out + O_WINS};
        pg8::gemm_phase<pg8::EpiKvq, pg8::StaticOrder, PG8_ALIGN, PG8_SP2>(F.lds + RING_OFF, g, S, E); }
    SEAM(6);
    if (IN(7)) { P7_BODY }
    SEAM(7);
    if (IN(8)) { P8_BODY }
    SEAM(8);
    if (IN(9)) { pg8::Gemm g{Op, (const bf16*)(ws + WS_WBOUT), MT, DM, DM}; pg8::StaticOrder S; S.init(MT, DM, F.G, c);
        pg8::EpiRes E{Hp, Hp + (size_t)MP * DM, Hp, HBp, SSQ + 2 * SSQ_STRIDE};
        pg8::gemm_phase<pg8::EpiRes, pg8::StaticOrder, PG8_ALIGN, PG8_SP2>(F.lds + RING_OFF, g, S, E); }
    SEAM(9);
    if (IN(10)) { pg8::Gemm g{HBp, (const bf16*)(ws + WS_WFIN1), MT, NFF, DM}; pg8::StaticOrder S; S.init(MT, NFF, F.G, c);
        pg8::EpiFfn E{ACTp, SSQ + 2 * SSQ_STRIDE};
        pg8::gemm_phase<pg8::EpiFfn, pg8::StaticOrder, PG8_ALIGN, PG8_SP2>(F.lds + RING_OFF, g, S, E); }
    SEAM(10);
    if (IN(11)) { pg8::Gemm g{ACTp, (const bf16*)(ws + WS_WFOUT1), MT, DM, DFF}; pg8::StaticOrder S; S.init(MT, DM, F.G, c);
        pg8::EpiRes E{Hp, Hp + (size_t)MP * DM, Hp, nullptr, nullptr};
        pg8::gemm_phase<pg8::EpiRes, pg8::StaticOrder, PG8_ALIGN, PG8_SP2>(F.lds + RING_OFF, g, S, E); }
    SEAM(11);
    if (IN(12)) { p_final(F, args); }
#undef IN
#undef SEAM
}

#ifndef MK_PER_PHASE
#define MK_PER_PHASE 0
#endif
extern "C" void kernel_launch(void* const* d_in, const int* in_sizes, int n_in, void* d_out, int out_size, void* d_ws, size_t ws_size, hipStream_t stream) {
    static int grid = 0;
    if (grid == 0) {
        if (n_in != 21 || out_size != (int)O_END || ws_size < WS_END) { fprintf(stderr, "kernel_launch: unexpected shapes (n_in %d out %d ws %zu)\n", n_in, out_size, ws_size); grid = -1; return; }
        int dev = 0, cus = 0, per_cu = 0;
        if (hipGetDevice(&dev) != hipSuccess || hipDeviceGetAttribute(&cus, hipDeviceAttributeMultiprocessorCount, dev) != hipSuccess) { grid = -1; return; }
        if (hipFuncSetAttribute((const void*)yoco_fwd, hipFuncAttributeMaxDynamicSharedMemorySize, LDS_BYTES) != hipSuccess) { fprintf(stderr, "kernel_launch: hipFuncSetAttribute failed\n"); grid = -1; return; }
        if (hipOccupancyMaxActiveBlocksPerMultiprocessor(&per_cu, (const void*)yoco_fwd, NWAVES * 64, LDS_BYTES) != hipSuccess || per_cu < 1) { fprintf(stderr, "kernel_launch: occupancy query says %d\n", per_cu); }
        (void)hipGetLastError();
        grid = cus;
    }
    if (grid < 0) return;
    if (hipMemsetAsync((char*)d_ws + WS_CTL, 0, CTL_ZERO_BYTES, stream) != hipSuccess) return;
    Args a{};
    for (int i = 0; i < 21; ++i) a.in[i] = (const float*)d_in[i];
    a.out = (float*)d_out; a.ws = (unsigned char*)d_ws;
#if MK_PER_PHASE
    for (int p = 0; p < N_PHASES - 1; ++p) { a.ph_lo = p; a.ph_hi = p + 1; hipLaunchKernelGGL(yoco_fwd, dim3(grid), dim3(NWAVES * 64), LDS_BYTES, stream, a); }
#else
    a.ph_lo = 0; a.ph_hi = N_PHASES; hipLaunchKernelGGL(yoco_fwd, dim3(grid), dim3(NWAVES * 64), LDS_BYTES, stream, a);
#endif
}
```

Before: 2.362 ms.

## Overlap sample-row GEMM tails with next phases; bf16 residual stream

```diff
diff --git a/kernel.hip b/kernel.hip
--- a/kernel.hip
+++ b/kernel.hip
@@ -65,23 +65,25 @@
 };
 struct EpiRes {
     static constexpr bool PERM = true, AFTER_DRAIN = false;
-    const float* base_p; const float* base_s; float* H; bf16_t* HB; float* ssqp;
+    const bf16_t* base; bf16_t* HB; float* ssqp;
     __device__ __forceinline__ void operator()(const f32x4 (&acc)[2][2][4][2], const Unit& u, int wr, int wc, int fr, int fq) const {
         const int row0 = u.pm * BM + wr * 64 + fr, col0 = u.pn * BM + wc * 32 + 8 * fq;
 #pragma unroll
         for (int ai = 0; ai < 2; ++ai)
 #pragma unroll
-            for (int m = 0; m < 4; ++m) { const int row = row0 + ai * HALF + m * 16;
-                const float* b = (row < E_MP ? base_p + (size_t)row * 1024 : base_s + (size_t)(row - E_MP) * 1024) + col0;
-                float* h = H + (size_t)row * 1024 + col0; float ss = 0.f;
-#pragma unroll
-                for (int bj = 0; bj < 2; ++bj) {
-                    const f32x4 h0 = *(const f32x4*)(b + bj * HALF) + acc[ai][bj][m][0], h1 = *(const f32x4*)(b + bj * HALF + 4) + acc[ai][bj][m][1];
-                    *(f32x4*)(h + bj * HALF) = h0; *(f32x4*)(h + bj * HALF + 4) = h1;
-                    if (HB) *(u32x4*)(HB + (size_t)row * 1024 + col0 + bj * HALF) = pack8(h0, h1);
-                    ss += (h0[0] * h0[0] + h0[1] * h0[1]) + (h0[2] * h0[2] + h0[3] * h0[3]) + (h1[0] * h1[0] + h1[1] * h1[1]) + (h1[2] * h1[2] + h1[3] * h1[3]); }
-                ss += __shfl_xor(ss, 16); ss += __shfl_xor(ss, 32);
-                if (fq == 0 && ssqp) ssqp[(size_t)row * 16 + u.pn * 4 + wc] = ss;
+            for (int m = 0; m < 4; ++m) { const int row = row0 + ai * HALF + m * 16; const size_t off = (size_t)row * 1024 + col0; float ss = 0.f;
+#pragma unroll
+                for (int bj = 0; bj < 2; ++bj) { const u32x4 bw = *(const u32x4*)(base + off + bj * HALF);
+                    f32x4 h0, h1;
+                    h0[0] = __builtin_bit_cast(float, bw.x << 16) + acc[ai][bj][m][0][0]; h0[1] = __builtin_bit_cast(float, bw.x & 0xffff0000u) + acc[ai][bj][m][0][1];
+                    h0[2] = __builtin_bit_cast(float, bw.y << 16) + acc[ai][bj][m][0][2]; h0[3] = __builtin_bit_cast(float, bw.y & 0xffff0000u) + acc[ai][bj][m][0][3];
+                    h1[0] = __builtin_bit_cast(float, bw.z << 16) + acc[ai][bj][m][1][0]; h1[1] = __builtin_bit_cast(float, bw.z & 0xffff0000u) + acc[ai][bj][m][1][1];
+                    h1[2] = __builtin_bit_cast(float, bw.w << 16) + acc[ai][bj][m][1][2]; h1[3] = __builtin_bit_cast(float, bw.w & 0xffff0000u) + acc[ai][bj][m][1][3];
+                    const u32x4 o = pack8(h0, h1); *(u32x4*)(HB + off + bj * HALF) = o;
+                    if (ssqp) { const float r0 = __builtin_bit_cast(float, o.x << 16), r1 = __builtin_bit_cast(float, o.x & 0xffff0000u), r2 = __builtin_bit_cast(float, o.y << 16), r3 = __builtin_bit_cast(float, o.y & 0xffff0000u),
+                                            r4 = __builtin_bit_cast(float, o.z << 16), r5 = __builtin_bit_cast(float, o.z & 0xffff0000u), r6 = __builtin_bit_cast(float, o.w << 16), r7 = __builtin_bit_cast(float, o.w & 0xffff0000u);
+                        ss += (r0 * r0 + r1 * r1) + (r2 * r2 + r3 * r3) + (r4 * r4 + r5 * r5) + (r6 * r6 + r7 * r7); } }
+                if (ssqp) { ss += __shfl_xor(ss, 16); ss += __shfl_xor(ss, 32); if (fq == 0) ssqp[(size_t)row * 16 + u.pn * 4 + wc] = ss; }
                 if (m & 1) asm volatile("" ::: "memory"); }
     }
 };
@@ -137,6 +139,14 @@
                 }
             }
     }
+};
+
+struct SubOrder {
+    int pm0, nM, nwg, Gs, cl;
+    __host__ __device__ void init(int pm0_, int nM_, int nN_, int Gs_, int cl_) { pm0 = pm0_; nM = nM_; nwg = nM_ * nN_; Gs = Gs_; cl = cl_; }
+    __host__ __device__ bool next(int i, Unit& u) const { if (cl < 0 || cl >= Gs) return false; const int L = i * Gs + cl; if (L >= nwg) return false; u.pm = pm0 + L % nM; u.pn = L / nM; return true; }
+    __device__ __forceinline__ void a_ready(const Unit&) const {}
+    __device__ __forceinline__ void done(const Unit&) const {}
 };
 template <class Epi, class Sched, bool ALIGN_EPI = false, bool SP2 = false>
 __device__ __forceinline__ void gemm_phase(PG8_LAS unsigned char* lds, const Gemm g, const Sched& S, const Epi& E) {
@@ -278,10 +288,10 @@
 constexpr size_t WS_WAIN = 2 * MiB, WS_WAOUT = 8 * MiB, WS_WFIN0 = 10 * MiB, WS_WFIN1 = 21 * MiB, WS_WFOUT0 = 32 * MiB, WS_WFOUT1 = 38 * MiB, WS_WKVQ = 44 * MiB, WS_WBOUT = 50 * MiB,
                  WS_W1T = 52 * MiB, WS_W2T = 53 * MiB, WS_PEB = 53 * MiB + 65536, WS_RSTD0 = 54 * MiB, WS_SSQ = 55 * MiB  , WS_GT = 60 * MiB  ,
                  WS_KCP = 64 * MiB  , WS_KCS = 65 * MiB  , WS_SELS = 82 * MiB,
-                 WS_XB = 96 * MiB, WS_BB = 132 * MiB, WS_VB = 168 * MiB, WS_Z = 204 * MiB, WS_H = 240 * MiB, WS_HB = 312 * MiB, WS_ACT = 348 * MiB, WS_KVB = 444 * MiB, WS_QB = 496 * MiB, WS_O = 532 * MiB, WS_END = 568 * MiB;
-static_assert(WS_XB + (size_t)MT * DM * 2 <= WS_BB && WS_H + (size_t)MT * DM * 4 <= WS_HB && WS_ACT + (size_t)MT * DFF * 2 <= WS_KVB && WS_KVB + (size_t)MT * NKV * 2 <= WS_QB && WS_O + (size_t)MT * DM * 2 <= WS_END, "ws map");
+                 WS_XB = 96 * MiB, WS_BB = 132 * MiB, WS_VB = 168 * MiB, WS_Z = 204 * MiB, WS_H = 240 * MiB, WS_HB = 312 * MiB, WS_ACT = 348 * MiB, WS_KVB = 444 * MiB, WS_QB = 496 * MiB, WS_O = 532 * MiB, WS_OTG = 568 * MiB  , WS_END = 600 * MiB;
+static_assert(WS_XB + (size_t)MT * DM * 2 <= WS_BB && WS_H + (size_t)MT * DM * 4 <= WS_HB && WS_ACT + (size_t)MT * DFF * 2 <= WS_KVB && WS_KVB + (size_t)MT * NKV * 2 <= WS_QB && WS_O + (size_t)MT * DM * 2 <= WS_OTG, "ws map");
 static_assert(WS_SSQ + 4 * (size_t)MT * 16 * 4 <= WS_GT && WS_GT + (size_t)MT * 48 * 4 <= WS_KCP && WS_KCS + (size_t)NBS * 128 * 512 * 2 <= WS_SELS, "ws map 2");
-constexpr int CW_TMO = 0, CW_CODE = 1, CW_BAR = 4096;
+constexpr int CW_TMO = 0, CW_CODE = 1, CW_Q8 = 64, CW_BAR = 4096;
 constexpr int RING_OFF = 0, RING_BYTES = 155648, LDSCTL_OFF = RING_BYTES, MISC_OFF = LDSCTL_OFF + 320, LDS_BYTES = 159744;
 
 #define GAS __attribute__((address_space(1)))
@@ -436,16 +446,24 @@
         for (int j = 0; j < 4; ++j) { v2u w; w.x = pk2(v[j].x, v[j].y); w.y = pk2(v[j].z, v[j].w); o8[64 * j] = w; }
         if (F.lane == 0) ((float*)(ws + WS_RSTD0))[m] = __builtin_amdgcn_rsqf(s * (1.0f / DM) + RMS_EPS);
     }
-    { const GAS f32x4* src = (const GAS f32x4*)A.in[I_SWIN]; GAS f32x4* dst = (GAS f32x4*)(A.out + O_WINS);
-      const size_t per = (size_t)504 * 128, total = (size_t)NBS * per; const size_t gt = (size_t)F.vcu * 512 + F.tid, GT_ = (size_t)F.G * 512;
-      for (size_t i = gt; i < total; i += GT_) { const size_t n = i / per, rem = i % per; dst[n * (512 * 128) + rem] = src[n * (512 * 128) + 8 * 128 + rem]; } }
-}
-__device__ __forceinline__ void p2_conv(Frame& F, const Args& A) {
+}
+__device__ __forceinline__ void p_wincopy(Frame& F, const Args& A, int cu_lo, int cu_cnt) {
+    const int cu = (int)blockIdx.x - cu_lo; if (cu < 0 || cu >= cu_cnt) return;
+    const GAS f32x4* src = (const GAS f32x4*)A.in[I_SWIN]; GAS f32x4* dst = (GAS f32x4*)(A.out + O_WINS);
+    const size_t per = (size_t)504 * 128, total = (size_t)NBS * per; const size_t gt = (size_t)cu * 512 + F.tid, GT_ = (size_t)cu_cnt * 512;
+    for (size_t i = gt; i < total; i += 4 * GT_) { f32x4 v[4];
+#pragma unroll
+        for (int j = 0; j < 4; ++j) { const size_t ii = i + j * GT_; if (ii < total) { const size_t n = ii / per, rem = ii % per; v[j] = __builtin_nontemporal_load(src + n * (512 * 128) + 8 * 128 + rem); } }
+#pragma unroll
+        for (int j = 0; j < 4; ++j) { const size_t ii = i + j * GT_; if (ii < total) { const size_t n = ii / per, rem = ii % per; __builtin_nontemporal_store(v[j], dst + n * (512 * 128) + rem); } } }
+}
+__device__ __forceinline__ void p2_conv(Frame& F, const Args& A, int row_lo, int row_hi, int cu_lo, int cu_cnt) {
     unsigned char* ws = A.ws; const bf16* VB = (const bf16*)(ws + WS_VB); const bf16* BB = (const bf16*)(ws + WS_BB); bf16* Z = (bf16*)(ws + WS_Z);
     const float* cw = A.in[I_ACONV]; const float* sc = A.in[I_SCONV];
-    const size_t gt = (size_t)F.vcu * 512 + F.tid, GT_ = (size_t)F.G * 512, total = (size_t)MT * 128;
+    const int cu = (int)blockIdx.x - cu_lo; if (cu < 0 || cu >= cu_cnt) return;
+    const size_t gt = (size_t)cu * 512 + F.tid, GT_ = (size_t)cu_cnt * 512, total = (size_t)(row_hi - row_lo) * 128;
     for (size_t i = gt; i < total; i += GT_) {
-        const int row = (int)(i >> 7), c8 = (int)(i & 127) * 8; int t, tlen; const float* pre = nullptr;
+        const int row = row_lo + (int)(i >> 7), c8 = (int)(i & 127) * 8; int t, tlen; const float* pre = nullptr;
         if (row < MP) { t = row & (TP - 1); tlen = TP; } else { const int rs = row - MP; t = rs & 7; tlen = TS; pre = sc + (size_t)(rs >> 3) * 2 * DM; }
         const v4u vb = *(const GAS v4u*)(BB + (size_t)row * DM + c8), v2 = *(const GAS v4u*)(VB + (size_t)row * DM + c8);
         float f1[8], f0[8];
@@ -475,75 +493,99 @@
             for (int e = 0; e < 8; ++e) dst[e] = vv[e]; }
     }
 }
-__device__ __forceinline__ void p_final(Frame& F, const Args& A) {
-    const float* H = (const float*)(A.ws + WS_H); const GAS f32x4* fw = (const GAS f32x4*)A.in[I_FNORMW] + F.lane;
-    const int gw = F.vcu * NWAVES + F.wave, NGW = F.G * NWAVES;
+__device__ __forceinline__ void p_final(Frame& F, const Args& A, int row_lo, int row_hi, int cu_lo, int cu_cnt) {
+    const bf16* HB = (const bf16*)(A.ws + WS_HB); const GAS f32x4* fw = (const GAS f32x4*)A.in[I_FNORMW];
+    const int cu = (int)blockIdx.x - cu_lo; if (cu < 0 || cu >= cu_cnt) return;
+    const int gw = cu * NWAVES + F.wave, NGW = cu_cnt * NWAVES;
     f32x4 w[4];
 #pragma unroll
-    for (int j = 0; j < 4; ++j) w[j] = fw[64 * j];
-    for (int m = gw; m < MT; m += NGW) {
-        const GAS f32x4* xr = (const GAS f32x4*)(H + (size_t)m * DM) + F.lane; f32x4 v[4]; float s = 0.f;
-#pragma unroll
-        for (int j = 0; j < 4; ++j) { v[j] = xr[64 * j]; s += (v[j].x * v[j].x + v[j].y * v[j].y) + (v[j].z * v[j].z + v[j].w * v[j].w); }
+    for (int j = 0; j < 4; ++j) w[j] = fw[4 * F.lane + j];
+    for (int m = row_lo + gw; m < row_hi; m += NGW) {
+        const GAS v4u* xr = (const GAS v4u*)(HB + (size_t)m * DM) + 2 * F.lane; const v4u a = xr[0], b = xr[1]; f32x4 v[4]; float s = 0.f;
+        v[0] = (f32x4){bf2f(a.x & 0xffffu), bf2f(a.x >> 16), bf2f(a.y & 0xffffu), bf2f(a.y >> 16)}; v[1] = (f32x4){bf2f(a.z & 0xffffu), bf2f(a.z >> 16), bf2f(a.w & 0xffffu), bf2f(a.w >> 16)};
+        v[2] = (f32x4){bf2f(b.x & 0xffffu), bf2f(b.x >> 16), bf2f(b.y & 0xffffu), bf2f(b.y >> 16)}; v[3] = (f32x4){bf2f(b.z & 0xffffu), bf2f(b.z >> 16), bf2f(b.w & 0xffffu), bf2f(b.w >> 16)};
+#pragma unroll
+        for (int j = 0; j < 4; ++j) s += (v[j].x * v[j].x + v[j].y * v[j].y) + (v[j].z * v[j].z + v[j].w * v[j].w);
         const float r = __builtin_amdgcn_rsqf(wave_sum(s) * (1.0f / DM) + RMS_EPS);
-        GAS f32x4* o = (GAS f32x4*)(A.out + (m < MP ? O_YP + (size_t)m * DM : O_YS + (size_t)(m - MP) * DM)) + F.lane;
-#pragma unroll
-        for (int j = 0; j < 4; ++j) o[64 * j] = v[j] * r * w[j];
+        GAS f32x4* o = (GAS f32x4*)(A.out + (m < MP ? O_YP + (size_t)m * DM : O_YS + (size_t)(m - MP) * DM)) + 4 * F.lane;
+#pragma unroll
+        for (int j = 0; j < 4; ++j) o[j] = v[j] * r * w[j];
     }
 }
 __device__ __forceinline__ void p_zero16(Frame& F, void* p, size_t bytes) {
     GAS v4u* d = (GAS v4u*)p; const size_t n = bytes / 16, gt = (size_t)F.vcu * 512 + F.tid, GT_ = (size_t)F.G * 512;
     for (size_t i = gt; i < n; i += GT_) d[i] = (v4u){0u, 0u, 0u, 0u};
 }
-constexpr int P7_IMG = 0, P7_IMG_BYTES = 144 * 512, P7_HID = P7_IMG_BYTES, P7_HID_STRIDE = 144;
-constexpr int P7_UNITS_P = NBP * 64 * 2, P7_UNITS_S = NBS * NPAGE * 2, P7_UNITS = P7_UNITS_P + P7_UNITS_S;
+constexpr int P7_IMG_BYTES = 144 * 512, P7_HID = 2 * P7_IMG_BYTES, P7_HID_STRIDE = 144;
+static_assert(P7_HID + 32 * P7_HID_STRIDE <= RING_BYTES, "compress LDS");
 __device__ __forceinline__ int p7_swz(int pos_l, int g, int dchunk) { return pos_l * 512 + g * 128 + ((dchunk ^ ((pos_l >> 4) & 3) ^ ((g >> 1) << 2)) << 4); }
-__device__ __forceinline__ void p7_compress(Frame& F, const Args& A) {
-    unsigned char* ws = A.ws; LAS unsigned char* img = F.lds + RING_OFF + P7_IMG; LAS unsigned char* hidp = F.lds + RING_OFF + P7_HID; LAS float* red = (LAS float*)img;
+struct P7Unit { int isp, seq, seg; };
+__device__ __forceinline__ bool p7_unit(int i, int cu2, int ncu2, P7Unit& U) {
+    if (i == 0) { if (cu2 >= NBP * 64) return false; U.isp = 1; U.seq = cu2 >> 6; U.seg = cu2 & 63; return true; }
+    const int v = (i - 1) * ncu2 + cu2; if (v >= NBS * NPAGE) return false; U.isp = 0; U.seq = v >> 4; U.seg = v & 15; return true;
+}
+struct P7Batch { f32x4 a[3], b[3]; };
+template <int C0, int NCH> __device__ __forceinline__ void p7_load(P7Batch& R, const P7Unit& U, int k, const Args& A, int tid) {
+    asm volatile("" : "+v"(tid));
+    const int pos0 = U.seg * 128;
+    if (U.isp) { const bf16* KVB = (const bf16*)(A.ws + WS_KVB);
+#pragma unroll
+        for (int i = 0; i < NCH; ++i) { const int c = tid + (C0 + i) * 512, pos_l = c >> 5, g = (c >> 3) & 3, dc = c & 7, pos = pos0 + pos_l; v4u r = (v4u){0u, 0u, 0u, 0u};
+            if (pos < TP) r = *(const GAS v4u*)(KVB + ((size_t)U.seq * TP + pos) * NKV + k * 256 + g * 64 + dc * 8);
+            R.a[i] = __builtin_bit_cast(f32x4, r); }
+    } else { const int* ptab = (const int*)A.in[I_PT]; const float* cache = A.in[I_CCMP];
+        const int pgA = ptab[U.seq * NPAGE + U.seg], pgB = U.seg < 15 ? ptab[U.seq * NPAGE + U.seg + 1] : 0;
+#pragma unroll
+        for (int i = 0; i < NCH; ++i) { const int c = tid + (C0 + i) * 512, pos_l = c >> 5, g = (c >> 3) & 3, dc = c & 7, pos = pos0 + pos_l;
+            R.a[i] = (f32x4){0.f, 0.f, 0.f, 0.f}; R.b[i] = R.a[i];
+            if (pos < PAST) { const float* s = cache + ((size_t)(pos_l < 128 ? pgA : pgB) * PAGE + (pos_l & 127)) * 512 + k * 256 + g * 64 + dc * 8; R.a[i] = *(const GAS f32x4*)s; R.b[i] = *(const GAS f32x4*)(s + 4); } }
+    }
+}
+template <int C0, int NCH> __device__ __forceinline__ void p7_store(const P7Batch& R, const P7Unit& U, LAS unsigned char* img, int tid) {
+    asm volatile("" : "+v"(tid));
+#pragma unroll
+    for (int i = 0; i < NCH; ++i) { const int c = tid + (C0 + i) * 512, pos_l = c >> 5, g = (c >> 3) & 3, dc = c & 7; v4u o;
+        if (U.isp) o = __builtin_bit_cast(v4u, R.a[i]);
+        else { o.x = pg8::cvt_pk_bf16(R.a[i][0], R.a[i][1]); o.y = pg8::cvt_pk_bf16(R.a[i][2], R.a[i][3]); o.z = pg8::cvt_pk_bf16(R.b[i][0], R.b[i][1]); o.w = pg8::cvt_pk_bf16(R.b[i][2], R.b[i][3]); }
+        *(LAS v4u*)(img + p7_swz(pos_l, g, dc)) = o; }
+}
+__device__ __forceinline__ void p7_compress(Frame& F, const Args& A, int mode) {
+    unsigned char* ws = A.ws; LAS unsigned char* L = F.lds + RING_OFF; LAS unsigned char* hidp = L + P7_HID;
     const bf16* W1T = (const bf16*)(ws + WS_W1T); const bf16* W2T = (const bf16*)(ws + WS_W2T); const float* PEB = (const float*)(ws + WS_PEB);
-    const bf16* KVB = (const bf16*)(ws + WS_KVB); const int* ptab = (const int*)A.in[I_PT]; const float* cache = A.in[I_CCMP];
     const int lane = F.lane, w = F.wave, tid = F.tid, l15 = lane & 15, lq = lane >> 4;
-    for (int u = F.vcu; u < P7_UNITS; u += F.G) {
-        const bool isp = u < P7_UNITS_P; int seq, seg, k;
-        if (isp) { seq = u >> 7; seg = (u >> 1) & 63; k = u & 1; } else { const int v = u - P7_UNITS_P; seq = v >> 5; seg = (v >> 1) & 15; k = v & 1; }
-        const int pos0 = seg * 128, plimit = isp ? TP : PAST, ntok = (isp ? seg == 63 : seg == 15) ? 7 : 8;
-        if (isp) {
-            v4u r[9];
-#pragma unroll
-            for (int i = 0; i < 9; ++i) { const int c = tid + i * 512, pos_l = c >> 5, g = (c >> 3) & 3, dc = c & 7, pos = pos0 + pos_l;
-                r[i] = (v4u){0u, 0u, 0u, 0u}; if (pos < plimit) r[i] = *(const GAS v4u*)(KVB + ((size_t)seq * TP + pos) * NKV + k * 256 + g * 64 + dc * 8); }
-#pragma unroll
-            for (int i = 0; i < 9; ++i) { const int c = tid + i * 512, pos_l = c >> 5, g = (c >> 3) & 3, dc = c & 7; *(LAS v4u*)(img + p7_swz(pos_l, g, dc)) = r[i]; }
-        } else {
-            const int pgA = ptab[seq * NPAGE + seg], pgB = seg < 15 ? ptab[seq * NPAGE + seg + 1] : 0;
-            f32x4 ra[9], rb[9];
-#pragma unroll
-            for (int i = 0; i < 9; ++i) { const int c = tid + i * 512, pos_l = c >> 5, g = (c >> 3) & 3, dc = c & 7, pos = pos0 + pos_l;
-                ra[i] = (f32x4){0.f, 0.f, 0.f, 0.f}; rb[i] = ra[i];
-                if (pos < plimit) { const float* s = cache + ((size_t)(pos_l < 128 ? pgA : pgB) * PAGE + (pos_l & 127)) * 512 + k * 256 + g * 64 + dc * 8; ra[i] = *(const GAS f32x4*)s; rb[i] = *(const GAS f32x4*)(s + 4); } }
-#pragma unroll
-            for (int i = 0; i < 9; ++i) { const int c = tid + i * 512, pos_l = c >> 5, g = (c >> 3) & 3, dc = c & 7;
-                v4u o; o.x = pg8::cvt_pk_bf16(ra[i][0], ra[i][1]); o.y = pg8::cvt_pk_bf16(ra[i][2], ra[i][3]); o.z = pg8::cvt_pk_bf16(rb[i][0], rb[i][1]); o.w = pg8::cvt_pk_bf16(rb[i][2], rb[i][3]);
-                *(LAS v4u*)(img + p7_swz(pos_l, g, dc)) = o; }
-        }
-        __syncthreads();
+    const int k = F.vcu & 1, cu2 = F.vcu >> 1, ncu2 = (F.G + 1 - k) >> 1;
+    bf16x8 bw[8][4];
+#pragma unroll
+    for (int kl = 0; kl < 8; ++kl)
+#pragma unroll
+        for (int nt = 0; nt < 4; ++nt) bw[kl][nt] = *(const GAS bf16x8*)(W1T + ((size_t)(k * 64 + nt * 16 + l15)) * 2048 + (8 * w + kl) * 32 + lq * 8);
+    P7Unit U, Un; P7Batch R;
+    int ui = mode; bool have = p7_unit(ui, cu2, ncu2, U);
+    if (have) { p7_load<0, 3>(R, U, k, A, tid); p7_store<0, 3>(R, U, L, tid); p7_load<3, 3>(R, U, k, A, tid); p7_store<3, 3>(R, U, L, tid); p7_load<6, 3>(R, U, k, A, tid); p7_store<6, 3>(R, U, L, tid); }
+    __syncthreads();
+    int buf = 0;
+    while (have) {
+        LAS unsigned char* img = L + buf * P7_IMG_BYTES; LAS unsigned char* nimg = L + (buf ^ 1) * P7_IMG_BYTES; LAS float* red = (LAS float*)img;
+        const bool hn = mode == 1 && p7_unit(ui + 1, cu2, ncu2, Un);
+        const int ntok = (U.isp ? U.seg == 63 : U.seg == 15) ? 7 : 8;
         f32x4 acc[2][4];
 #pragma unroll
         for (int a = 0; a < 2; ++a)
 #pragma unroll
             for (int b = 0; b < 4; ++b) acc[a][b] = (f32x4){0.f, 0.f, 0.f, 0.f};
-#pragma unroll 2
-        for (int kl = 0; kl < 8; ++kl) { const int ks = 8 * w + kl, j = ks >> 1, dh = ks & 1;
-            bf16x8 bfr[4], afr[2];
-#pragma unroll
-            for (int nt = 0; nt < 4; ++nt) bfr[nt] = *(const GAS bf16x8*)(W1T + ((size_t)(k * 64 + nt * 16 + l15)) * 2048 + ks * 32 + lq * 8);
+        if (hn) p7_load<0, 3>(R, Un, k, A, tid);
+#pragma unroll
+        for (int kl = 0; kl < 8; ++kl) { const int ks = 8 * w + kl, j = ks >> 1, dh = ks & 1; bf16x8 afr[2];
+            if (kl == 3 && hn) { p7_store<0, 3>(R, Un, nimg, tid); p7_load<3, 3>(R, Un, k, A, tid); }
+            if (kl == 6 && hn) { p7_store<3, 3>(R, Un, nimg, tid); p7_load<6, 3>(R, Un, k, A, tid); }
 #pragma unroll
             for (int mt = 0; mt < 2; ++mt) { const int tok = mt * 4 + (l15 >> 2), g = l15 & 3, pos_l = 16 * tok + j; afr[mt] = *(const LAS bf16x8*)(img + p7_swz(pos_l, g, dh * 4 + lq)); }
 #pragma unroll
             for (int mt = 0; mt < 2; ++mt)
 #pragma unroll
-                for (int nt = 0; nt < 4; ++nt) acc[mt][nt] = __builtin_amdgcn_mfma_f32_16x16x32_bf16(afr[mt], bfr[nt], acc[mt][nt], 0, 0, 0);
-        }
+                for (int nt = 0; nt < 4; ++nt) acc[mt][nt] = __builtin_amdgcn_mfma_f32_16x16x32_bf16(afr[mt], bw[kl][nt], acc[mt][nt], 0, 0, 0);
+        }
+        if (hn) p7_store<6, 3>(R, Un, nimg, tid);
         __syncthreads();
 #pragma unroll
         for (int mt = 0; mt < 2; ++mt)
@@ -565,13 +607,14 @@
             for (int k2 = 0; k2 < 2; ++k2) { const bf16x8 af = *(const LAS bf16x8*)(hidp + (mt * 16 + l15) * P7_HID_STRIDE + k2 * 64 + lq * 16);
                 const bf16x8 bf = *(const GAS bf16x8*)(W2T + ((size_t)(k * 64 + nt * 16 + l15)) * 64 + k2 * 32 + lq * 8);
                 a2 = __builtin_amdgcn_mfma_f32_16x16x32_bf16(af, bf, a2, 0, 0, 0); }
-            const int tok = mt * 4 + lq; bf16* kc = isp ? (bf16*)(ws + WS_KCP) + (((size_t)seq * 512 + seg * 8 + tok) * 2 + k) * 256 : (bf16*)(ws + WS_KCS) + (((size_t)seq * 128 + seg * 8 + tok) * 2 + k) * 256;
+            const int tok = mt * 4 + lq; bf16* kc = U.isp ? (bf16*)(ws + WS_KCP) + (((size_t)U.seq * 512 + U.seg * 8 + tok) * 2 + k) * 256 : (bf16*)(ws + WS_KCS) + (((size_t)U.seq * 128 + U.seg * 8 + tok) * 2 + k) * 256;
 #pragma unroll
             for (int rg = 0; rg < 4; ++rg) kc[rg * 64 + nt * 16 + l15] = (bf16)(tok < ntok ? f2bf(a2[rg]) : 0u); }
-        __syncthreads();
-    }
-}
-#define P7_BODY p7_compress(F, args);
+        U = Un; have = hn; ++ui; buf ^= 1;
+    }
+    __syncthreads();
+}
+
 constexpr int KT_STRIDE = 144, VT_STRIDE = 160;
 constexpr float S_NEG = -1.0e30f, M_INIT = -1000.0f, RESC_THR = 8.0f;
 typedef short s16x4 __attribute__((ext_vector_type(4)));
@@ -698,21 +741,129 @@
 }
 
 __device__ __forceinline__ unsigned pick4(const unsigned (&a)[4], int i) { return i == 0 ? a[0] : i == 1 ? a[1] : i == 2 ? a[2] : a[3]; }
-constexpr int P8_KT = 0, P8_VT = 2 * 64 * KT_STRIDE, P8_IMP = P8_VT + 2 * 64 * VT_STRIDE, P8_SELB = P8_IMP + 64 * 132 * 4, P8_OT = P8_SELB + 64 * 16, P8_END = P8_OT + 8 * 8192;
-static_assert(P8_END <= RING_BYTES, "attention LDS");
-__device__ __forceinline__ void p8_load(const bf16* kbase, const bf16* vbase, size_t row_stride, int tid, v4u& kr, v4u& vr) {
-    asm volatile("" : "+v"(tid));
-    const int row = tid >> 3, ch = tid & 7; kr = *(const GAS v4u*)(kbase + (size_t)row * row_stride + ch * 8); vr = *(const GAS v4u*)(vbase + (size_t)row * row_stride + ch * 8); }
-__device__ __forceinline__ void p8_store(LAS unsigned char* kt, LAS unsigned char* vt, int tid, const v4u& kr, const v4u& vr) {
-    asm volatile("" : "+v"(tid));
-    const int row = tid >> 3, ch = tid & 7; *(LAS v4u*)(kt + row * KT_STRIDE + ch * 16) = kr; *(LAS v4u*)(vt + row * VT_STRIDE + ch * 16) = vr; }
+constexpr int P8_GB = 65536, P8_SELB = 2 * P8_GB, P8_IMP = P8_GB  , P8_END = P8_SELB + 64 * 16;
+static_assert(P8_END <= RING_BYTES && 64 * 132 * 4 <= P8_GB, "attention LDS");
+__device__ __forceinline__ float rowmax4(float x) {
+    auto r = __builtin_amdgcn_permlane16_swap(__float_as_uint(x), __float_as_uint(x), false, false); x = fmaxf(__uint_as_float(r[0]), __uint_as_float(r[1]));
+    auto q = __builtin_amdgcn_permlane32_swap(__float_as_uint(x), __float_as_uint(x), false, false); return fmaxf(__uint_as_float(q[0]), __uint_as_float(q[1]));
+}
+__device__ __forceinline__ float rowsum4(float x) {
+    auto r = __builtin_amdgcn_permlane16_swap(__float_as_uint(x), __float_as_uint(x), false, false); x = __uint_as_float(r[0]) + __uint_as_float(r[1]);
+    auto q = __builtin_amdgcn_permlane32_swap(__float_as_uint(x), __float_as_uint(x), false, false); return __uint_as_float(q[0]) + __uint_as_float(q[1]);
+}
+struct TileAddr { int kofs[2]; int vofs[4]; };
+__device__ __forceinline__ void tile_addr(TileAddr& T, int lane) {
+    const int l15 = lane & 15, lq = lane >> 4, qp = l15 >> 2, p = l15 & 3, r7 = ((lq & 1) << 2) | qp;
+#pragma unroll
+    for (int ks = 0; ks < 2; ++ks) T.kofs[ks] = l15 * 128 + (((ks * 4 + lq) ^ (l15 & 7)) << 4);
+#pragma unroll
+    for (int dt = 0; dt < 4; ++dt) T.vofs[dt] = (4 * lq + qp) * 128 + (((dt * 2 + (p >> 1)) ^ r7) << 4) + (p & 1) * 8;
+}
+template <int MODE>
+__device__ __forceinline__ void wave_block2(const LAS unsigned char* kt, const LAS unsigned char* vt, const TileAddr& T, const bf16x8 (&qf)[2][2], AttState& st, const float (&bias)[2], const bool (&act)[2],
+                                            bool boundary, const int (&lo)[2], const int (&hi)[2], int lane, LAS float* imp_row0, int imp_blk0, int imp_stride) {
+    const int l15 = lane & 15, lq = lane >> 4;
+    if (!act[0] && !act[1]) return;
+    bf16x8 kf[4][2];
+#pragma unroll
+    for (int t = 0; t < 4; ++t)
+#pragma unroll
+        for (int ks = 0; ks < 2; ++ks) kf[t][ks] = *(const LAS bf16x8*)(kt + t * 2048 + T.kofs[ks]);
+    f32x4 s[2][4];
+#pragma unroll
+    for (int c = 0; c < 2; ++c) { if (!act[c]) continue;
+        const float c0 = bias[c] - st.m[c];
+#pragma unroll
+        for (int t = 0; t < 4; ++t) { s[c][t] = (f32x4){c0, c0, c0, c0};
+            s[c][t] = __builtin_amdgcn_mfma_f32_16x16x32_bf16(kf[t][0], qf[c][0], s[c][t], 0, 0, 0);
+            s[c][t] = __builtin_amdgcn_mfma_f32_16x16x32_bf16(kf[t][1], qf[c][1], s[c][t], 0, 0, 0); } }
+    bf16x8 vf[2][4];
+    if (MODE != 1) {
+#pragma unroll
+        for (int G = 0; G < 2; ++G)
+#pragma unroll
+            for (int dt = 0; dt < 4; ++dt) { const s16x4 a = tr_read(vt + G * 4096 + T.vofs[dt]), b = tr_read(vt + G * 4096 + 2048 + T.vofs[dt]);
+                vf[G][dt] = (bf16x8){a[0], a[1], a[2], a[3], b[0], b[1], b[2], b[3]}; }
+    }
+    bf16x8 pfr[2][2];
+#pragma unroll
+    for (int c = 0; c < 2; ++c) {
+        if (!act[c]) continue;
+        if (boundary) { const int l2 = lo[c] - 4 * lq, h2 = hi[c] - 4 * lq;
+#pragma unroll
+            for (int t = 0; t < 4; ++t)
+#pragma unroll
+                for (int r = 0; r < 4; ++r) { const int kk = t * 16 + r; if (kk < l2 || kk > h2) s[c][t][r] = S_NEG; } }
+        float mx = fmaxf(fmaxf(s[c][0][0], s[c][0][1]), fmaxf(s[c][0][2], s[c][0][3]));
+#pragma unroll
+        for (int t = 1; t < 4; ++t) mx = fmaxf(mx, fmaxf(fmaxf(s[c][t][0], s[c][t][1]), fmaxf(s[c][t][2], s[c][t][3])));
+        mx = rowmax4(mx);
+        if (MODE == 1) {
+            const float dl = fmaxf(mx, 0.f), f = __builtin_amdgcn_exp2f(-dl); st.m[c] += dl; float a = 0.f;
+#pragma unroll
+            for (int t = 0; t < 4; ++t)
+#pragma unroll
+                for (int r = 0; r < 4; ++r) a += __builtin_amdgcn_exp2f(s[c][t][r] - dl);
+            st.l[c] = st.l[c] * f + a;
+            continue;
+        }
+        if (MODE == 0) {
+            if (__any(mx > RESC_THR)) {
+                const float dl = fmaxf(mx, 0.f), f = __builtin_amdgcn_exp2f(-dl); st.m[c] += dl; st.l[c] *= f;
+#pragma unroll
+                for (int t = 0; t < 4; ++t) s[c][t] = s[c][t] - dl;
+#pragma unroll
+                for (int r = 0; r < 4; ++r) { const float fr = __shfl(f, 4 * lq + r);
+#pragma unroll
+                    for (int dt = 0; dt < 4; ++dt) st.o[c][dt][r] *= fr; }
+            }
+        }
+        float a = 0.f;
+#pragma unroll
+        for (int t = 0; t < 4; ++t)
+#pragma unroll
+            for (int r = 0; r < 4; ++r) { s[c][t][r] = __builtin_amdgcn_exp2f(s[c][t][r]); a += s[c][t][r]; }
+        if (MODE == 0) st.l[c] += a;
+        if (MODE == 2) {
+            const float li = st.l[c];
+#pragma unroll
+            for (int t = 0; t < 4; ++t) { s[c][t] = s[c][t] * li;
+                float ia = 2.f * (s[c][t][0] + s[c][t][1] + s[c][t][2]) + s[c][t][3], ib = s[c][t][3];
+                ia += __shfl_xor(ia, 1); ia += __shfl_xor(ia, 2); ib += __shfl_xor(ib, 1); ib += __shfl_xor(ib, 2);
+                if ((l15 & 3) == 0) { LAS float* ir = imp_row0 + (c * 4 + (l15 >> 2)) * imp_stride + imp_blk0 + 4 * t + lq; atomicAdd((float*)ir, ia); atomicAdd((float*)(ir + 1), ib); } }
+        }
+#pragma unroll
+        for (int G = 0; G < 2; ++G) {
+            v4u pw; pw.x = pg8::cvt_pk_bf16(s[c][2 * G][0], s[c][2 * G][1]); pw.y = pg8::cvt_pk_bf16(s[c][2 * G][2], s[c][2 * G][3]); pw.z = pg8::cvt_pk_bf16(s[c][2 * G + 1][0], s[c][2 * G + 1][1]); pw.w = pg8::cvt_pk_bf16(s[c][2 * G + 1][2], s[c][2 * G + 1][3]);
+            pfr[c][G] = __builtin_bit_cast(bf16x8, pw); }
+    }
+    if (MODE == 1) return;
+#pragma unroll
+    for (int G = 0; G < 2; ++G)
+#pragma unroll
+        for (int c = 0; c < 2; ++c) { if (!act[c]) continue;
+#pragma unroll
+            for (int dt = 0; dt < 4; ++dt) st.o[c][dt] = __builtin_amdgcn_mfma_f32_16x16x32_bf16(pfr[c][G], vf[G][dt], st.o[c][dt], 0, 0, 0); }
+}
+__device__ __forceinline__ void p8_dma_group(const bf16* kbase, const bf16* vbase, size_t row_stride, int blk0, int nblk, LAS unsigned char* gb, int w, int lane) {
+    asm volatile("" : "+v"(lane));
+    const size_t loff = (size_t)(8 * w + (lane >> 3)) * row_stride + (((lane & 7) ^ (lane >> 3)) << 3);
+#pragma unroll
+    for (int i = 0; i < 4; ++i) { const int blk = blk0 + (i < nblk ? i : nblk - 1); const size_t boff = (size_t)blk * 64 * row_stride + loff;
+        __builtin_amdgcn_global_load_lds((const unsigned*)(kbase + boff), (LAS unsigned*)(gb + i * 16384 + w * 1024), 16, 0, 0);
+        __builtin_amdgcn_global_load_lds((const unsigned*)(vbase + boff), (LAS unsigned*)(gb + i * 16384 + 8192 + w * 1024), 16, 0, 0); }
+}
+#define P8_WAITV(n) asm volatile("s_waitcnt vmcnt(" #n ")" ::: "memory")
+#define P8_BARRIER() do { asm volatile("s_waitcnt lgkmcnt(0)" ::: "memory"); __builtin_amdgcn_s_barrier(); asm volatile("" ::: "memory"); } while (0)
 
 __device__ __forceinline__ void p8_prompt_unit(Frame& F, const Args& A, int b, int qb, int g) {
     unsigned char* ws = A.ws; const bf16* KVB = (const bf16*)(ws + WS_KVB); const bf16* QB = (const bf16*)(ws + WS_QB); const bf16* KCP = (const bf16*)(ws + WS_KCP);
     const float* GT = (const float*)(ws + WS_GT); bf16* O = (bf16*)(ws + WS_O);
     LAS unsigned char* L = F.lds + RING_OFF; LAS float* IMP = (LAS float*)(L + P8_IMP); LAS unsigned* SELB = (LAS unsigned*)(L + P8_SELB);
-    const int lane = F.lane, w = F.wave, tid = F.tid, l15 = lane & 15, lq = lane >> 4;
+    const int lane = F.lane, w = F.wave, l15 = lane & 15, lq = lane >> 4;
     const size_t rowbase = (size_t)b * TP + (size_t)qb * 64;
+    float* OTG = (float*)(ws + WS_OTG) + ((size_t)F.vcu * NWAVES + w) * 2048 + lane;
+    TileAddr T; tile_addr(T, lane);
     bf16x8 qf[2][2];
 #pragma unroll
     for (int c = 0; c < 2; ++c)
@@ -720,38 +871,41 @@
         for (int ks = 0; ks < 2; ++ks) qf[c][ks] = *(const GAS bf16x8*)(QB + (rowbase + 8 * w + 4 * c + (l15 >> 2)) * DM + g * 256 + (l15 & 3) * 64 + ks * 32 + lq * 8);
     int tl[2]; tl[0] = 8 * w + (l15 >> 2); tl[1] = tl[0] + 4;
     for (int i = lane; i < 8 * 132; i += 64) IMP[w * 8 * 132 + i] = 0.f;
-    LAS float* OT = (LAS float*)(L + P8_OT) + w * 2048 + lane;
-    AttState st; v4u kr, vr; const float zb[2] = {0.f, 0.f}; const bool on[2] = {true, true};
+    AttState st; const float zb[2] = {0.f, 0.f}; const bool on[2] = {true, true};
     auto combine = [&](int br) {
 #pragma unroll
-        for (int c = 0; c < 2; ++c) { float linv[4]; if (br == 0) {
-#pragma unroll
-                for (int r = 0; r < 4; ++r) linv[r] = 1.f; } else att_finish(st, c, lane, linv);
+        for (int c = 0; c < 2; ++c) { float linv[4];
+            if (br == 0) {
+#pragma unroll
+                for (int r = 0; r < 4; ++r) linv[r] = 1.f; }
+            else { const float li = 1.0f / fmaxf(rowsum4(st.l[c]), 1e-30f);
+#pragma unroll
+                for (int r = 0; r < 4; ++r) linv[r] = __shfl(li, 4 * lq + r); }
 #pragma unroll
             for (int r = 0; r < 4; ++r) { const float gt = GT[(rowbase + 8 * w + 4 * c + lq) * 48 + g * 12 + r * 3 + br] * linv[r];
 #pragma unroll
-                for (int d = 0; d < 4; ++d) { LAS float* p = OT + ((c * 4 + d) * 4 + r) * 64; const float v = gt * st.o[c][d][r]; *p = br == 0 ? v : *p + v; } } }
+                for (int d = 0; d < 4; ++d) { float* p = OTG + ((c * 4 + d) * 4 + r) * 64; const float v = gt * st.o[c][d][r];
+                    if (br == 0) *p = v; else if (br == 1) *p += v;
+                    else O[(rowbase + 8 * w + 4 * c + lq) * DM + g * 256 + r * 64 + d * 16 + l15] = (bf16)f2bf(*p + v); } } }
     };
-    const int ncv = 4 * qb + 3, ncb = (ncv + 63) >> 6;
+    const int ncv = 4 * qb + 3, ncb = (ncv + 63) >> 6, ncg = (ncb + 3) >> 2;
     const bf16* kc0 = KCP + (size_t)b * 512 * 512 + g * 64;
     int clo[2] = {0, 0}, chi[2];
     att_init(st);
     for (int pass = 0; pass < 2; ++pass) {
         if (pass == 1) {
 #pragma unroll
-            for (int c = 0; c < 2; ++c) { float l = st.l[c]; l += __shfl_xor(l, 16); l += __shfl_xor(l, 32); st.l[c] = 1.0f / fmaxf(l, 1e-30f); } }
-        __syncthreads();
-        p8_load(kc0, kc0 + 256, 512, tid, kr, vr); p8_store(L + P8_KT, L + P8_VT, tid, kr, vr);
-        __syncthreads();
-        for (int blk = 0; blk < ncb; ++blk) {
-            const int buf = blk & 1;
-            if (blk + 1 < ncb) p8_load(kc0 + (size_t)(blk + 1) * 64 * 512, kc0 + (size_t)(blk + 1) * 64 * 512 + 256, 512, tid, kr, vr);
-#pragma unroll
-            for (int c = 0; c < 2; ++c) chi[c] = ((qb * 64 + tl[c] - 31) >> 4) - 64 * blk;
-            if (pass == 0) wave_block<4, 1>(L + P8_KT + buf * 64 * KT_STRIDE, L + P8_VT + buf * 64 * VT_STRIDE, qf, st, zb, on, true, clo, chi, lane, nullptr, 0, 0);
-            else           wave_block<4, 2>(L + P8_KT + buf * 64 * KT_STRIDE, L + P8_VT + buf * 64 * VT_STRIDE, qf, st, zb, on, true, clo, chi, lane, IMP + w * 8 * 132, blk * 16, 132);
-            if (blk + 1 < ncb) p8_store(L + P8_KT + (buf ^ 1) * 64 * KT_STRIDE, L + P8_VT + (buf ^ 1) * 64 * VT_STRIDE, tid, kr, vr);
-            __syncthreads();
+            for (int c = 0; c < 2; ++c) st.l[c] = 1.0f / fmaxf(rowsum4(st.l[c]), 1e-30f); }
+        for (int gi = 0; gi < ncg; ++gi) {
+            const int nb = ncb - 4 * gi < 4 ? ncb - 4 * gi : 4;
+            p8_dma_group(kc0, kc0 + 256, 512, 4 * gi, nb, L, w, lane);
+            P8_WAITV(0); P8_BARRIER();
+            for (int i = 0; i < nb; ++i) { const int blk = 4 * gi + i;
+#pragma unroll
+                for (int c = 0; c < 2; ++c) chi[c] = ((qb * 64 + tl[c] - 31) >> 4) - 64 * blk;
+                if (pass == 0) wave_block2<1>(L + i * 16384, L + i * 16384 + 8192, T, qf, st, zb, on, true, clo, chi, lane, nullptr, 0, 0);
+                else           wave_block2<2>(L + i * 16384, L + i * 16384 + 8192, T, qf, st, zb, on, true, clo, chi, lane, IMP + w * 8 * 132, blk * 16, 132); }
+            P8_BARRIER();
         }
     }
     combine(0);
@@ -766,51 +920,46 @@
 #pragma unroll
         for (int i = 0; i < 4; ++i) { mysel[c][i] = SELB[tl[c] * 4 + i];
             usel[c][i] = __builtin_amdgcn_readfirstlane(SELB[(8 * w + 4 * c + 0) * 4 + i] | SELB[(8 * w + 4 * c + 1) * 4 + i] | SELB[(8 * w + 4 * c + 2) * 4 + i] | SELB[(8 * w + 4 * c + 3) * 4 + i]); }
+    P8_BARRIER();
     {
         att_init(st);
         const bf16* k0 = KVB + (size_t)b * TP * NKV + 512 + g * 64; int lo2[2] = {0, 0}, hi2[2] = {tl[0], tl[1]};
-        __syncthreads();
-        p8_load(k0, k0 + 256, NKV, tid, kr, vr); p8_store(L + P8_KT, L + P8_VT, tid, kr, vr);
-        __syncthreads();
-        for (int jb = 0; jb <= qb; ++jb) {
-            const int buf = jb & 1;
-            if (jb < qb) p8_load(k0 + (size_t)(jb + 1) * 64 * NKV, k0 + (size_t)(jb + 1) * 64 * NKV + 256, NKV, tid, kr, vr);
-            float bias[2]; bool act[2];
-#pragma unroll
-            for (int c = 0; c < 2; ++c) { bias[c] = ((pick4(mysel[c], jb >> 5) >> (jb & 31)) & 1u) ? 0.f : S_NEG; act[c] = ((pick4(usel[c], jb >> 5) >> (jb & 31)) & 1u) != 0u; }
-            wave_block<4, 0>(L + P8_KT + buf * 64 * KT_STRIDE, L + P8_VT + buf * 64 * VT_STRIDE, qf, st, bias, act, jb == qb, lo2, hi2, lane, nullptr, 0, 0);
-            if (jb < qb) p8_store(L + P8_KT + (buf ^ 1) * 64 * KT_STRIDE, L + P8_VT + (buf ^ 1) * 64 * VT_STRIDE, tid, kr, vr);
-            __syncthreads();
+        const int nblk = qb + 1, ng = (nblk + 3) >> 2;
+        p8_dma_group(k0, k0 + 256, NKV, 0, nblk < 4 ? nblk : 4, L, w, lane);
+        for (int gi = 0; gi < ng; ++gi) {
+            LAS unsigned char* gb = L + (gi & 1) * P8_GB;
+            if (gi + 1 < ng) { const int n2 = nblk - 4 * (gi + 1); p8_dma_group(k0, k0 + 256, NKV, 4 * (gi + 1), n2 < 4 ? n2 : 4, L + ((gi + 1) & 1) * P8_GB, w, lane); P8_WAITV(8); }
+            else P8_WAITV(0);
+            P8_BARRIER();
+            const int nb = nblk - 4 * gi < 4 ? nblk - 4 * gi : 4;
+            for (int i = 0; i < nb; ++i) { const int jb = 4 * gi + i; float bias[2]; bool act[2];
+#pragma unroll
+                for (int c = 0; c < 2; ++c) { bias[c] = ((pick4(mysel[c], jb >> 5) >> (jb & 31)) & 1u) ? 0.f : S_NEG; act[c] = ((pick4(usel[c], jb >> 5) >> (jb & 31)) & 1u) != 0u; }
+                wave_block2<0>(gb + i * 16384, gb + i * 16384 + 8192, T, qf, st, bias, act, jb == qb, lo2, hi2, lane, nullptr, 0, 0); }
+            P8_BARRIER();
         }
         combine(1);
     }
     {
         att_init(st);
-        const int jb0 = qb >= 8 ? qb - 8 : 0;
-        const bf16* k0 = KVB + (size_t)b * TP * NKV + 1024 + g * 64;
-        __syncthreads();
-        p8_load(k0 + (size_t)jb0 * 64 * NKV, k0 + (size_t)jb0 * 64 * NKV + 256, NKV, tid, kr, vr); p8_store(L + P8_KT, L + P8_VT, tid, kr, vr);
-        __syncthreads();
-        for (int jb = jb0; jb <= qb; ++jb) {
-            const int buf = (jb - jb0) & 1;
-            if (jb < qb) p8_load(k0 + (size_t)(jb + 1) * 64 * NKV, k0 + (size_t)(jb + 1) * 64 * NKV + 256, NKV, tid, kr, vr);
-            int lo2[2], hi2[2]; const bool low = (qb >= 8 && jb == qb - 8), top = (jb == qb);
-#pragma unroll
-            for (int c = 0; c < 2; ++c) { lo2[c] = low ? tl[c] : 0; hi2[c] = top ? tl[c] : 63; }
-            wave_block<4, 0>(L + P8_KT + buf * 64 * KT_STRIDE, L + P8_VT + buf * 64 * VT_STRIDE, qf, st, zb, on, low || top, lo2, hi2, lane, nullptr, 0, 0);
-            if (jb < qb) p8_store(L + P8_KT + (buf ^ 1) * 64 * KT_STRIDE, L + P8_VT + (buf ^ 1) * 64 * VT_STRIDE, tid, kr, vr);
-            __syncthreads();
+        const int jb0 = qb >= 8 ? qb - 8 : 0, nblk = qb - jb0 + 1, ng = (nblk + 3) >> 2;
+        const bf16* k0 = KVB + ((size_t)b * TP + (size_t)jb0 * 64) * NKV + 1024 + g * 64;
+        p8_dma_group(k0, k0 + 256, NKV, 0, nblk < 4 ? nblk : 4, L, w, lane);
+        for (int gi = 0; gi < ng; ++gi) {
+            LAS unsigned char* gb = L + (gi & 1) * P8_GB;
+            if (gi + 1 < ng) { const int n2 = nblk - 4 * (gi + 1); p8_dma_group(k0, k0 + 256, NKV, 4 * (gi + 1), n2 < 4 ? n2 : 4, L + ((gi + 1) & 1) * P8_GB, w, lane); P8_WAITV(8); }
+            else P8_WAITV(0);
+            P8_BARRIER();
+            const int nb = nblk - 4 * gi < 4 ? nblk - 4 * gi : 4;
+            for (int i = 0; i < nb; ++i) { const int jb = jb0 + 4 * gi + i; int lo2[2], hi2[2]; const bool low = (qb >= 8 && jb == qb - 8), top = (jb == qb);
+#pragma unroll
+                for (int c = 0; c < 2; ++c) { lo2[c] = low ? tl[c] : 0; hi2[c] = top ? tl[c] : 63; }
+                wave_block2<0>(gb + i * 16384, gb + i * 16384 + 8192, T, qf, st, zb, on, low || top, lo2, hi2, lane, nullptr, 0, 0); }
+            P8_BARRIER();
         }
         combine(2);
     }
-#pragma unroll
-    for (int c = 0; c < 2; ++c)
-#pragma unroll
-        for (int r = 0; r < 4; ++r)
-#pragma unroll
-            for (int d = 0; d < 4; ++d) O[(rowbase + 8 * w + 4 * c + lq) * DM + g * 256 + r * 64 + d * 16 + l15] = (bf16)f2bf(OT[((c * 4 + d) * 4 + r) * 64]);
-}
-
+}
 constexpr int P8S_WAVE = 11008, P8S_KT = 0, P8S_VT = 32 * KT_STRIDE, P8S_IMP = P8S_VT + 32 * VT_STRIDE, P8S_OL = 8 * P8S_WAVE, P8S_ML = P8S_OL + 8 * 8192, P8S_END = P8S_ML + 8 * 256;
 static_assert(P8S_IMP + 8 * 40 * 4 <= P8S_WAVE && P8S_END <= RING_BYTES, "sample attention LDS");
 struct P8sRegs { f32x4 k[8], v[8]; };
@@ -972,10 +1121,16 @@
 __device__ __forceinline__ void p8_attention(Frame& F, const Args& A) {
     for (int ub = 2 * F.vcu; ub < NBS * 4; ub += 2 * F.G) { const int u = ub + (F.wave >> 2); p8_sample_pair(F, A, u < NBS * 4 ? u : 0, u < NBS * 4); }
     __syncthreads();
-    for (int u = F.vcu; u < NBP * 128 * 4; u += F.G) { const int qb = 127 - (u >> 3), b = (u >> 2) & 1, g = u & 3; p8_prompt_unit(F, A, b, qb, g); }
-}
-#define P8_BODY p8_attention(F, args);
-constexpr int N_PHASES = 14;
+    for (;;) {
+        if (F.tid == 0) F.MISC[16] = __hip_atomic_fetch_add((unsigned*)(F.ctl + CW_Q8), 1u, __ATOMIC_RELAXED, __HIP_MEMORY_SCOPE_AGENT);
+        __syncthreads();
+        const int u = (int)F.MISC[16];
+        __syncthreads();
+        if (u >= NBP * 128 * 4) break;
+        const int qb = 127 - (u >> 3), b = (u >> 2) & 1, g = u & 3; p8_prompt_unit(F, A, b, qb, g);
+    }
+}
+constexpr int N_PHASES = 15;
 __global__ void __launch_bounds__(NWAVES * 64, 2) yoco_fwd(Args args) {
     extern __shared__ __attribute__((aligned(16))) unsigned char lds[];
     Frame F;
@@ -998,47 +1153,50 @@
     float* const SSQ = (float*)(ws + WS_SSQ); constexpr size_t SSQ_STRIDE = (size_t)MT * 16;
     const int c = (int)blockIdx.x;
 
+    const bf16* const WAIN = (const bf16*)(ws + WS_WAIN); const bf16* const WAOUT = (const bf16*)(ws + WS_WAOUT); const bf16* const WKVQ = (const bf16*)(ws + WS_WKVQ); const bf16* const WBOUT = (const bf16*)(ws + WS_WBOUT);
+    float* const SSQ0 = SSQ, * const SSQ1 = SSQ + SSQ_STRIDE, * const SSQ2 = SSQ + 2 * SSQ_STRIDE;
+#define GEMM(EPI, E, SCH, S, Ap, Wp, N_, K_) pg8::gemm_phase<pg8::EPI, pg8::SCH, PG8_ALIGN, PG8_SP2>(F.lds + RING_OFF, pg8::Gemm{Ap, Wp, MT, N_, K_}, S, E)
     if (IN(0)) { p0_prologue(F, args); }
     SEAM(0);
-    if (IN(1)) { pg8::Gemm g{XB, (const bf16*)(ws + WS_WAIN), MT, NAIN, DM}; pg8::StaticOrder S; S.init(MT, NAIN, F.G, c);
-        pg8::EpiAin E{VBp, BBp, (const float*)(ws + WS_RSTD0)};
-        pg8::gemm_phase<pg8::EpiAin, pg8::StaticOrder, PG8_ALIGN, PG8_SP2>(F.lds + RING_OFF, g, S, E); }
+    if (IN(1)) { pg8::StaticOrder S; S.init(MP, NAIN, F.G, c); pg8::EpiAin E{VBp, BBp, (const float*)(ws + WS_RSTD0)}; GEMM(EpiAin, E, StaticOrder, S, XB, WAIN, NAIN, DM); }
     SEAM(1);
-    if (IN(2)) { p2_conv(F, args); }
+    if (IN(2)) { if (c < 48) { pg8::SubOrder S; S.init(64, 4, 12, 48, c); pg8::EpiAin E{VBp, BBp, (const float*)(ws + WS_RSTD0)}; GEMM(EpiAin, E, SubOrder, S, XB, WAIN, NAIN, DM); }
+                 else p2_conv(F, args, 0, MP, 48, F.G - 48); }
     SEAM(2);
-    if (IN(3)) { pg8::Gemm g{Zp, (const bf16*)(ws + WS_WAOUT), MT, DM, DM}; pg8::StaticOrder S; S.init(MT, DM, F.G, c);
-        pg8::EpiRes E{args.in[I_XP], args.in[I_XS], Hp, HBp, SSQ + 0 * SSQ_STRIDE};
-        pg8::gemm_phase<pg8::EpiRes, pg8::StaticOrder, PG8_ALIGN, PG8_SP2>(F.lds + RING_OFF, g, S, E); }
+    if (IN(3)) { { pg8::StaticOrder S; S.init(MP, DM, F.G, c); pg8::EpiRes E{XB, HBp, SSQ0}; GEMM(EpiRes, E, StaticOrder, S, Zp, WAOUT, DM, DM); }
+                 p2_conv(F, args, MP, MT, 0, F.G); }
     SEAM(3);
-    if (IN(4)) { pg8::Gemm g{HBp, (const bf16*)(ws + WS_WFIN0), MT, NFF, DM}; pg8::StaticOrder S; S.init(MT, NFF, F.G, c);
-        pg8::EpiFfn E{ACTp, SSQ + 0 * SSQ_STRIDE};
-        pg8::gemm_phase<pg8::EpiFfn, pg8::StaticOrder, PG8_ALIGN, PG8_SP2>(F.lds + RING_OFF, g, S, E); }
+    if (IN(4)) { if (c >= 240) { pg8::SubOrder S; S.init(64, 4, 4, 16, c - 240); pg8::EpiRes E{XB, HBp, SSQ0}; GEMM(EpiRes, E, SubOrder, S, Zp, WAOUT, DM, DM); }
+                 { pg8::StaticOrder S; S.init(MP, NFF, F.G, c); pg8::EpiFfn E{ACTp, SSQ0}; GEMM(EpiFfn, E, StaticOrder, S, HBp, (const bf16*)(ws + WS_WFIN0), NFF, DM); } }
     SEAM(4);
-    if (IN(5)) { pg8::Gemm g{ACTp, (const bf16*)(ws + WS_WFOUT0), MT, DM, DFF}; pg8::StaticOrder S; S.init(MT, DM, F.G, c);
-        pg8::EpiRes E{Hp, Hp + (size_t)MP * DM, Hp, HBp, SSQ + 1 * SSQ_STRIDE};
-        pg8::gemm_phase<pg8::EpiRes, pg8::StaticOrder, PG8_ALIGN, PG8_SP2>(F.lds + RING_OFF, g, S, E); }
+    if (IN(5)) { { pg8::StaticOrder S; S.init(MP, DM, F.G, c); pg8::EpiRes E{HBp, HBp, SSQ1}; GEMM(EpiRes, E, StaticOrder, S, ACTp, (const bf16*)(ws + WS_WFOUT0), DM, DFF); }
+                 if (c < 88) { pg8::SubOrder S; S.init(64, 4, 22, 88, c); pg8::EpiFfn E{ACTp, SSQ0}; GEMM(EpiFfn, E, SubOrder, S, HBp, (const bf16*)(ws + WS_WFIN0), NFF, DM); } }
     SEAM(5);
-    if (IN(6)) { pg8::Gemm g{HBp, (const bf16*)(ws + WS_WKVQ), MT, NKVQ, DM}; pg8::StaticOrder S; S.init(MT, NKVQ, F.G, c);
-        pg8::EpiKvq E{KVBp, QBp, GTp, SSQ + 1 * SSQ_STRIDE, args.out + O_CMPP, args.out + O_CMPS, args.out + O_SLCP, args.out + O_SLCS, args.out + O_WINP, args.out + O_WINS};
-        pg8::gemm_phase<pg8::EpiKvq, pg8::StaticOrder, PG8_ALIGN, PG8_SP2>(F.lds + RING_OFF, g, S, E); }
+    if (IN(6)) { pg8::EpiKvq EK{KVBp, QBp, GTp, SSQ1, args.out + O_CMPP, args.out + O_CMPS, args.out + O_SLCP, args.out + O_SLCS, args.out + O_WINP, args.out + O_WINS};
+                 if (c >= 240) { pg8::SubOrder S; S.init(64, 4, 4, 16, c - 240); pg8::EpiRes E{HBp, HBp, SSQ1}; GEMM(EpiRes, E, SubOrder, S, ACTp, (const bf16*)(ws + WS_WFOUT0), DM, DFF); }
+                 else { pg8::StaticOrder S; S.init(MP, NKVQ, 240, c); GEMM(EpiKvq, EK, StaticOrder, S, HBp, WKVQ, NKVQ, DM); } }
     SEAM(6);
-    if (IN(7)) { P7_BODY }
+    if (IN(7)) { if (c < 44) { pg8::SubOrder S; S.init(64, 4, 11, 44, c); pg8::EpiKvq EK{KVBp, QBp, GTp, SSQ1, args.out + O_CMPP, args.out + O_CMPS, args.out + O_SLCP, args.out + O_SLCS, args.out + O_WINP, args.out + O_WINS};
+                     GEMM(EpiKvq, EK, SubOrder, S, HBp, WKVQ, NKVQ, DM); }
+                 p7_compress(F, args, 0); }
     SEAM(7);
-    if (IN(8)) { P8_BODY }
+    if (IN(8)) { p7_compress(F, args, 1); }
     SEAM(8);
-    if (IN(9)) { pg8::Gemm g{Op, (const bf16*)(ws + WS_WBOUT), MT, DM, DM}; pg8::StaticOrder S; S.init(MT, DM, F.G, c);
-        pg8::EpiRes E{Hp, Hp + (size_t)MP * DM, Hp, HBp, SSQ + 2 * SSQ_STRIDE};
-        pg8::gemm_phase<pg8::EpiRes, pg8::StaticOrder, PG8_ALIGN, PG8_SP2>(F.lds + RING_OFF, g, S, E); }
+    if (IN(9)) { p8_attention(F, args); }
     SEAM(9);
-    if (IN(10)) { pg8::Gemm g{HBp, (const bf16*)(ws + WS_WFIN1), MT, NFF, DM}; pg8::StaticOrder S; S.init(MT, NFF, F.G, c);
-        pg8::EpiFfn E{ACTp, SSQ + 2 * SSQ_STRIDE};
-        pg8::gemm_phase<pg8::EpiFfn, pg8::StaticOrder, PG8_ALIGN, PG8_SP2>(F.lds + RING_OFF, g, S, E); }
+    if (IN(10)) { pg8::StaticOrder S; S.init(MP, DM, F.G, c); pg8::EpiRes E{HBp, HBp, SSQ2}; GEMM(EpiRes, E, StaticOrder, S, Op, WBOUT, DM, DM); }
     SEAM(10);
-    if (IN(11)) { pg8::Gemm g{ACTp, (const bf16*)(ws + WS_WFOUT1), MT, DM, DFF}; pg8::StaticOrder S; S.init(MT, DM, F.G, c);
-        pg8::EpiRes E{Hp, Hp + (size_t)MP * DM, Hp, nullptr, nullptr};
-        pg8::gemm_phase<pg8::EpiRes, pg8::StaticOrder, PG8_ALIGN, PG8_SP2>(F.lds + RING_OFF, g, S, E); }
+    if (IN(11)) { if (c >= 240) { pg8::SubOrder S; S.init(64, 4, 4, 16, c - 240); pg8::EpiRes E{HBp, HBp, SSQ2}; GEMM(EpiRes, E, SubOrder, S, Op, WBOUT, DM, DM); }
+                  { pg8::StaticOrder S; S.init(MP, NFF, F.G, c); pg8::EpiFfn E{ACTp, SSQ2}; GEMM(EpiFfn, E, StaticOrder, S, HBp, (const bf16*)(ws + WS_WFIN1), NFF, DM); } }
     SEAM(11);
-    if (IN(12)) { p_final(F, args); }
+    if (IN(12)) { { pg8::StaticOrder S; S.init(MP, DM, F.G, c); pg8::EpiRes E{HBp, HBp, nullptr}; GEMM(EpiRes, E, StaticOrder, S, ACTp, (const bf16*)(ws + WS_WFOUT1), DM, DFF); }
+                  if (c < 88) { pg8::SubOrder S; S.init(64, 4, 22, 88, c); pg8::EpiFfn E{ACTp, SSQ2}; GEMM(EpiFfn, E, SubOrder, S, HBp, (const bf16*)(ws + WS_WFIN1), NFF, DM); } }
+    SEAM(12);
+    if (IN(13)) { if (c >= 240) { pg8::SubOrder S; S.init(64, 4, 4, 16, c - 240); pg8::EpiRes E{HBp, HBp, nullptr}; GEMM(EpiRes, E, SubOrder, S, ACTp, (const bf16*)(ws + WS_WFOUT1), DM, DFF); }
+                  else { p_final(F, args, 0, MP, 0, 240); p_wincopy(F, args, 0, 240); } }
+    SEAM(13);
+    if (IN(14)) { p_final(F, args, MP, MT, 0, F.G); }
+#undef GEMM
 #undef IN
 #undef SEAM
 }
@@ -1063,7 +1221,7 @@
     for (int i = 0; i < 21; ++i) a.in[i] = (const float*)d_in[i];
     a.out = (float*)d_out; a.ws = (unsigned char*)d_ws;
 #if MK_PER_PHASE
-    for (int p = 0; p < N_PHASES - 1; ++p) { a.ph_lo = p; a.ph_hi = p + 1; hipLaunchKernelGGL(yoco_fwd, dim3(grid), dim3(NWAVES * 64), LDS_BYTES, stream, a); }
+    for (int p = 0; p < N_PHASES; ++p) { a.ph_lo = p; a.ph_hi = p + 1; hipLaunchKernelGGL(yoco_fwd, dim3(grid), dim3(NWAVES * 64), LDS_BYTES, stream, a); }
 #else
     a.ph_lo = 0; a.ph_hi = N_PHASES; hipLaunchKernelGGL(yoco_fwd, dim3(grid), dim3(NWAVES * 64), LDS_BYTES, stream, a);
 #endif
```

Result: faster. 2.070 ms (-12.4%).
